# Performance work log

Hardware: AMD Instinct MI355X
Metric: run time of the kernel (lower is better)

## Reference

```python
"""Hybrid chunk-causal streaming-encoder block (Griffin-style gated parallel merge).

One pre-norm residual layer with two parallel token mixers fed by ONE combined input projection:
  A: multi-head latent attention (low-rank q / kv latents, decoupled shared rotary key), dense chunk-causal.
  B: DSA-style sparse attention: a lightweight ReLU indexer scores keys, each query keeps top-k admissible
     keys, gathers them and attends with a T5 relative-position bias.
Each branch output is multiplied by its own SiLU gate path (Mamba-style widening), projected to D_MODEL,
weighted by a per-channel sigmoid gate computed from the normalised input, summed, and passed through one
output projection. Final RMSNorm.

Input  x: (BATCH, SEQ, D_MODEL) float32 (+ weights, see setup_inputs)
Output   : (BATCH, SEQ, D_MODEL)
"""
import jax, jax.numpy as jnp
from jax import lax
import numpy as np

D_MODEL = 1024
BATCH = 4
SEQ = 8192
DEPTH = 1

CHUNK = 64
Q_BLOCK = 128
EPS = 1e-6
MLA_HEADS = 8
MLA_NOPE = 64
MLA_ROPE = 32
MLA_V = 64
MLA_Q_RANK = 384
MLA_KV_RANK = 256
ROPE_BASE = 10000.0
MLA_WIDTH = MLA_HEADS * MLA_V
DSA_HEADS = 8
DSA_HEAD_DIM = 64
DSA_WIDTH = DSA_HEADS * DSA_HEAD_DIM
IDX_HEADS = 8
IDX_DIM = 32
TOPK_MAX = 256
REL_BUCKETS = 32
REL_MAX_DIST = 128

IN_SPLITS = (MLA_Q_RANK, MLA_KV_RANK, MLA_ROPE, MLA_WIDTH,
             DSA_WIDTH, DSA_WIDTH, DSA_WIDTH, DSA_WIDTH,
             IDX_HEADS * IDX_DIM, IDX_DIM, IDX_HEADS,
             D_MODEL, D_MODEL)
IN_TOTAL = sum(IN_SPLITS)


def rmsnorm(x, g):
    xf = x.astype(jnp.float32)
    y = xf * lax.rsqrt(jnp.mean(xf * xf, axis=-1, keepdims=True) + EPS)
    return (y * g.astype(jnp.float32)).astype(x.dtype)


def rope(x, pos):
    half = x.shape[-1] // 2
    freqs = ROPE_BASE ** (-jnp.arange(half, dtype=jnp.float32) / half)
    ang = pos.astype(jnp.float32)[:, None] * freqs[None, :]
    cos = jnp.cos(ang)[None, :, None, :].astype(x.dtype)
    sin = jnp.sin(ang)[None, :, None, :].astype(x.dtype)
    x1, x2 = x[..., :half], x[..., half:]
    return jnp.concatenate([x1 * cos - x2 * sin, x1 * sin + x2 * cos], axis=-1)


def t5_bucket(rel):
    nb = REL_BUCKETS // 2
    max_exact = nb // 2
    ret = (rel > 0).astype(jnp.int32) * nb
    n = jnp.abs(rel)
    nf = jnp.maximum(n, 1).astype(jnp.float32)
    large = max_exact + (jnp.log(nf / max_exact) / np.log(REL_MAX_DIST / max_exact)
                         * (nb - max_exact)).astype(jnp.int32)
    large = jnp.minimum(large, nb - 1)
    return ret + jnp.where(n < max_exact, n, large)


def to_blocks(a):
    return jnp.moveaxis(a.reshape((a.shape[0], -1, Q_BLOCK) + a.shape[2:]), 1, 0)


def from_blocks(a):
    a = jnp.moveaxis(a, 0, 1)
    return a.reshape((a.shape[0], -1) + a.shape[3:])


def mla_attention(q_nope, q_pe, k_nope, k_pe, v, pos):
    scale = (MLA_NOPE + MLA_ROPE) ** -0.5
    key_chunk = pos // CHUNK

    def block(args):
        qn, qp, qpos = args
        logits = (jnp.einsum('bqhd,bkhd->bhqk', qn, k_nope)
                  + jnp.einsum('bqhr,bkr->bhqk', qp, k_pe))
        logits = logits.astype(jnp.float32) * scale
        mask = key_chunk[None, :] <= (qpos // CHUNK)[:, None]
        logits = jnp.where(mask[None, None], logits, -jnp.inf)
        p = jax.nn.softmax(logits, axis=-1).astype(v.dtype)
        return jnp.einsum('bhqk,bkhd->bqhd', p, v)

    out = lax.map(block, (to_blocks(q_nope), to_blocks(q_pe), pos.reshape(-1, Q_BLOCK)))
    return from_blocks(out)


def dsa_attention(q, k, v, q_idx, k_idx, w_idx, rel_bias, pos, topk):
    scale = DSA_HEAD_DIM ** -0.5
    key_chunk = pos // CHUNK
    gather = jax.vmap(lambda src, ids: src[ids])

    def block(args):
        qb, qi, wi, qpos = args
        qchunk = qpos // CHUNK
        s = jnp.einsum('bqhd,bkd->bqhk', qi, k_idx).astype(jnp.float32) * (IDX_DIM ** -0.5)
        score = jnp.einsum('bqhk,bqh->bqk', jax.nn.relu(s),
                           wi.astype(jnp.float32) * (IDX_HEADS ** -0.5))
        admissible = key_chunk[None, :] <= qchunk[:, None]
        score = jnp.where(admissible[None], score, -jnp.inf)
        _, idx = lax.top_k(score, topk)
        valid = (idx // CHUNK) <= qchunk[None, :, None]
        k_sel = gather(k, idx)
        v_sel = gather(v, idx)
        logits = jnp.einsum('bqhd,bqkhd->bhqk', qb, k_sel).astype(jnp.float32) * scale
        bias = rel_bias[t5_bucket(idx - qpos[None, :, None])]
        logits = logits + jnp.transpose(bias, (0, 3, 1, 2)).astype(jnp.float32)
        logits = jnp.where(valid[:, None], logits, -jnp.inf)
        p = jax.nn.softmax(logits, axis=-1).astype(v.dtype)
        return jnp.einsum('bhqk,bqkhd->bqhd', p, v_sel)

    out = lax.map(block, (to_blocks(q), to_blocks(q_idx), to_blocks(w_idx),
                          pos.reshape(-1, Q_BLOCK)))
    return from_blocks(out)


def setup_inputs(seed: int = 0) -> dict:
    key = jax.random.key(seed)
    ks = jax.random.split(key, 13)

    def dense(k, shape):
        return jax.random.normal(k, shape, jnp.float32) * shape[-2] ** -0.5

    def gain(k, shape):
        return 1.0 + 0.05 * jax.random.normal(k, shape, jnp.float32)

    return {
        'x': jax.random.normal(ks[0], (BATCH, SEQ, D_MODEL), jnp.float32),
        'norm_g': gain(ks[1], (DEPTH, D_MODEL)),
        'w_in': dense(ks[2], (DEPTH, D_MODEL, IN_TOTAL)),
        'g_q_lat': gain(ks[3], (DEPTH, MLA_Q_RANK)),
        'w_uq': dense(ks[4], (DEPTH, MLA_Q_RANK, MLA_HEADS * (MLA_NOPE + MLA_ROPE))),
        'g_kv_lat': gain(ks[5], (DEPTH, MLA_KV_RANK)),
        'w_ukv': dense(ks[6], (DEPTH, MLA_KV_RANK, MLA_HEADS * (MLA_NOPE + MLA_V))),
        'w_o_a': dense(ks[7], (DEPTH, MLA_WIDTH, D_MODEL)),
        'w_o_b': dense(ks[8], (DEPTH, DSA_WIDTH, D_MODEL)),
        'w_out': dense(ks[9], (DEPTH, D_MODEL, D_MODEL)),
        'rel_bias': 0.5 * jax.random.normal(ks[10], (REL_BUCKETS, DSA_HEADS), jnp.float32),
        'final_g': gain(ks[11], (D_MODEL,)),
    }


def reference(x, norm_g, w_in, g_q_lat, w_uq, g_kv_lat, w_ukv, w_o_a, w_o_b, w_out,
              rel_bias, final_g):
    B, S, _ = x.shape
    pos = jnp.arange(S, dtype=jnp.int32)
    topk = min(TOPK_MAX, S // 4)
    cuts = np.cumsum(IN_SPLITS)[:-1].tolist()
    for l in range(DEPTH):
        h = rmsnorm(x, norm_g[l])
        (q_lat, c_kv, k_rope, z_a, q_b, k_b, v_b, z_b,
         q_idx, k_idx, w_idx, gate_a, gate_b) = jnp.split(h @ w_in[l], cuts, axis=-1)

        q = (rmsnorm(q_lat, g_q_lat[l]) @ w_uq[l]).reshape(B, S, MLA_HEADS, MLA_NOPE + MLA_ROPE)
        q_nope, q_pe = q[..., :MLA_NOPE], rope(q[..., MLA_NOPE:], pos)
        kv = (rmsnorm(c_kv, g_kv_lat[l]) @ w_ukv[l]).reshape(B, S, MLA_HEADS, MLA_NOPE + MLA_V)
        k_nope, v_a = kv[..., :MLA_NOPE], kv[..., MLA_NOPE:]
        k_pe = rope(k_rope[:, :, None, :], pos)[:, :, 0, :]
        y_a = mla_attention(q_nope, q_pe, k_nope, k_pe, v_a, pos).reshape(B, S, MLA_WIDTH)
        y_a = y_a * jax.nn.silu(z_a)

        y_b = dsa_attention(q_b.reshape(B, S, DSA_HEADS, DSA_HEAD_DIM),
                            k_b.reshape(B, S, DSA_HEADS, DSA_HEAD_DIM),
                            v_b.reshape(B, S, DSA_HEADS, DSA_HEAD_DIM),
                            q_idx.reshape(B, S, IDX_HEADS, IDX_DIM), k_idx, w_idx,
                            rel_bias, pos, topk).reshape(B, S, DSA_WIDTH)
        y_b = y_b * jax.nn.silu(z_b)

        merged = (jax.nn.sigmoid(gate_a) * (y_a @ w_o_a[l])
                  + jax.nn.sigmoid(gate_b) * (y_b @ w_o_b[l]))
        x = x + merged @ w_out[l]
    return rmsnorm(x, final_g)
```

## Files before the change

kernel.hip:

```cpp
#include <hip/hip_runtime.h>
#include <stdint.h>
#include <stdio.h>

namespace pg8 {
#define PG8_LAS __attribute__((address_space(3)))
typedef unsigned short bf16_t;
typedef short bf16x8 __attribute__((ext_vector_type(8)));
typedef float f32x4 __attribute__((ext_vector_type(4)));
typedef unsigned u32x4 __attribute__((ext_vector_type(4)));
constexpr int BM = 256, BK = 64, HALF = 128, HTB = HALF * BK * 2  , STAGE_BYTES = 8 * HTB, NXCD = 8, WGM = 8;

__host__ __device__ __forceinline__ int lds_byte(int r, int c) { const int st = (r >> 4) * 2 + (c >> 5), rr = r & 15, cc = c & 31, ob = rr * 64 + cc * 2; return st * 1024 + (ob ^ (((ob >> 9) & 1) << 5)); }
__host__ __device__ __forceinline__ void stage_rc(int b, int& R, int& C) { const int st = b / 1024, sb = b % 1024, swz = sb ^ (((sb >> 9) & 1) << 5); R = (st >> 1) * 16 + swz / 64; C = (st & 1) * 32 + (swz % 64) / 2; }
__host__ __device__ __forceinline__ int perm32(int rho) { const int n = rho >> 4, i = rho & 15; return 8 * (i >> 2) + 4 * n + (i & 3); }

struct Unit { int pm, pn; };
struct Gemm { const bf16_t* A; int lda; const bf16_t* Bt; int M, N, K; };

struct StaticOrder {
    int nM, nN, nwg, G, c;
    __host__ __device__ void init(int M, int N, int G_, int c_) { nM = M / BM; nN = N / BM; nwg = nM * nN; G = G_; c = c_; }
    __host__ __device__ bool next(int i, Unit& u) const {
        const long L = (long)i * G + c; if (L >= nwg) return false;
        int wgid = (int)L; { const int q = nwg / NXCD, r = nwg % NXCD, xcd = wgid % NXCD, off = wgid / NXCD; wgid = (xcd < r ? xcd * (q + 1) : r * (q + 1) + (xcd - r) * q) + off; }
        const int nig = WGM * nN, gid = wgid / nig, fm = gid * WGM, gsz = (nM - fm) < WGM ? (nM - fm) : WGM;
        u.pm = fm + ((wgid % nig) % gsz); u.pn = (wgid % nig) / gsz; return true;
    }
    __device__ __forceinline__ void a_ready(const Unit&) const {}
    __device__ __forceinline__ void done(const Unit&) const {}
};

__device__ __forceinline__ unsigned cvt_pk_bf16(float lo, float hi) { unsigned r; asm volatile("v_cvt_pk_bf16_f32 %0, %1, %2" : "=v"(r) : "v"(lo), "v"(hi)); return r; }
template <class Epi, class Sched, bool ALIGN_EPI = false, bool SP2 = false>
__device__ __forceinline__ void gemm_phase(PG8_LAS unsigned char* lds, const Gemm g, const Sched& S, const Epi& E) {
    int tid_ = threadIdx.x; asm volatile("" : "+v"(tid_));
    const int tid = tid_, wid = __builtin_amdgcn_readfirstlane(tid >> 6), lane = tid & 63, wr = wid >> 2, wc = wid & 3, fr = lane & 15, fq = lane >> 4;
    int K_ = g.K; asm volatile("" : "+s"(K_));
    const int K = K_, nt = K / BK;
    unsigned voffA[2], voffB[2];
#pragma unroll
    for (int i = 0; i < 2; ++i) { int R, C; stage_rc(tid * 16 + i * 8192, R, C); const int Rb = Epi::PERM ? ((R & ~31) + perm32(R & 31)) : R;
        voffA[i] = (unsigned)(R * g.lda + C) * 2u; voffB[i] = (unsigned)(Rb * K + C) * 2u; }
    const size_t kstep = (size_t)(BK * 2);
    const size_t hstepA = (size_t)HALF * g.lda * 2, hstepB = (size_t)HALF * K * 2;
    const size_t tstepA = 2 * hstepA, tstepB = 2 * hstepB;
    const unsigned ldsw = (unsigned)wid * 1024u;
    const int aoff = lds_byte(wr * 64 + fr, fq * 8), boff = lds_byte(wc * 32 + fr, fq * 8);
#define PG8_SA(b, h) (((b) * 2 + (h)) * HTB)
#define PG8_SB(b, h) ((4 + (b) * 2 + (h)) * HTB)
#define PG8_STAGE(bufoff, gbase, voff) do { _Pragma("unroll") for (int _i = 0; _i < 2; ++_i) \
        __builtin_amdgcn_global_load_lds((const unsigned*)((const char*)(gbase) + (voff)[_i]), (PG8_LAS unsigned*)(lds + (bufoff) + ldsw + _i * 8192), 16, 0, 0); } while (0)
#define PG8_LDA(dst, b, h) do { _Pragma("unroll") for (int m = 0; m < 4; ++m) _Pragma("unroll") for (int k = 0; k < 2; ++k) dst[m][k] = *(const PG8_LAS bf16x8*)(lds + PG8_SA(b, h) + aoff + m * 2048 + k * 1024); } while (0)
#define PG8_LDB(dst, b, h) do { _Pragma("unroll") for (int n = 0; n < 2; ++n) _Pragma("unroll") for (int k = 0; k < 2; ++k) dst[n][k] = *(const PG8_LAS bf16x8*)(lds + PG8_SB(b, h) + boff + n * 2048 + k * 1024); } while (0)
#define PG8_MMA(ai, bj, At, Bt) do { __builtin_amdgcn_s_setprio(1); _Pragma("unroll") for (int m = 0; m < 4; ++m) _Pragma("unroll") for (int n = 0; n < 2; ++n) _Pragma("unroll") for (int k = 0; k < 2; ++k) \
        acc[ai][bj][m][n] = __builtin_amdgcn_mfma_f32_16x16x32_bf16(Bt[n][k], At[m][k], acc[ai][bj][m][n], 0, 0, 0); __builtin_amdgcn_s_setprio(0); } while (0)
#define PG8_WAIT_V(n) asm volatile("s_waitcnt vmcnt(" #n ")" ::: "memory")
#define PG8_WAIT_L(n) asm volatile("s_waitcnt lgkmcnt(" #n ")" ::: "memory")
#define PG8_BAR __builtin_amdgcn_s_barrier()
#define PG8_SCHED __builtin_amdgcn_sched_barrier(0)
    Unit cur, nxt; int ui = 0;
    if (!S.next(0, cur)) return;
    f32x4 acc[2][2][4][2];
#pragma unroll
    for (int a = 0; a < 2; ++a)
#pragma unroll
        for (int b = 0; b < 2; ++b)
#pragma unroll
            for (int m = 0; m < 4; ++m)
#pragma unroll
                for (int n = 0; n < 2; ++n) acc[a][b][m][n] = (f32x4){0.f, 0.f, 0.f, 0.f};
    bf16x8 At[4][2], B0[2][2], B1[2][2];
    const char* cA = (const char*)g.A + (size_t)cur.pm * tstepA; const char* cB = (const char*)g.Bt + (size_t)cur.pn * tstepB;
    S.a_ready(cur);
    if constexpr (SP2) {
        PG8_STAGE(PG8_SB(0, 0), cB, voffB); PG8_STAGE(PG8_SB(0, 1), cB + hstepB, voffB); PG8_STAGE(PG8_SA(0, 0), cA, voffA); PG8_STAGE(PG8_SA(0, 1), cA + hstepA, voffA);
        if (wr == 1) PG8_BAR;
        PG8_WAIT_V(2); PG8_BAR;
        PG8_STAGE(PG8_SB(1, 0), cB + kstep, voffB); PG8_STAGE(PG8_SA(1, 0), cA + kstep, voffA); PG8_STAGE(PG8_SB(1, 1), cB + hstepB + kstep, voffB);
        PG8_WAIT_V(6); PG8_BAR;
    } else {
        PG8_STAGE(PG8_SB(0, 0), cB, voffB); PG8_STAGE(PG8_SA(0, 0), cA, voffA); PG8_STAGE(PG8_SB(0, 1), cB + hstepB, voffB); PG8_STAGE(PG8_SA(0, 1), cA + hstepA, voffA);
        if (wr == 1) PG8_BAR;
        PG8_WAIT_V(4); PG8_BAR;
        PG8_STAGE(PG8_SB(1, 0), cB + kstep, voffB); PG8_STAGE(PG8_SA(1, 0), cA + kstep, voffA); PG8_STAGE(PG8_SB(1, 1), cB + hstepB + kstep, voffB);
        PG8_WAIT_V(6); PG8_BAR;
    }
    for (;;) {
        const bool has_next = S.next(ui + 1, nxt);
        const char* nA = has_next ? (const char*)g.A + (size_t)nxt.pm * tstepA : cA; const char* nB = has_next ? (const char*)g.Bt + (size_t)nxt.pn * tstepB : cB;
        for (int t = 0; t < nt; t += 2) {
            const bool last = (t == nt - 2);
            const char* a1 = cA + (size_t)(t + 1) * kstep;
            const char* a2 = last ? nA : cA + (size_t)(t + 2) * kstep; const char* b2 = last ? nB : cB + (size_t)(t + 2) * kstep;
            const char* a3 = a2 + kstep; const char* b3 = b2 + kstep;
            if (last && has_next) S.a_ready(nxt);
            if constexpr (SP2) {
            PG8_LDB(B0, 0, 0); PG8_LDB(B1, 0, 1); PG8_SCHED; PG8_LDA(At, 0, 0); PG8_STAGE(PG8_SA(1, 1), a1 + hstepA, voffA);
            PG8_WAIT_V(8); PG8_WAIT_L(0); PG8_BAR; PG8_MMA(0, 0, At, B0); PG8_MMA(0, 1, At, B1); PG8_BAR; PG8_SCHED;
            PG8_LDA(At, 0, 1); PG8_STAGE(PG8_SB(0, 0), b2, voffB); PG8_STAGE(PG8_SB(0, 1), b2 + hstepB, voffB); PG8_STAGE(PG8_SA(0, 0), a2, voffA);
            PG8_WAIT_V(8); PG8_WAIT_L(0); PG8_BAR; PG8_MMA(1, 0, At, B0); PG8_MMA(1, 1, At, B1); PG8_BAR; PG8_SCHED;
            PG8_LDB(B0, 1, 0); PG8_LDB(B1, 1, 1); PG8_SCHED; PG8_LDA(At, 1, 0); PG8_STAGE(PG8_SA(0, 1), a2 + hstepA, voffA);
            PG8_WAIT_V(8); PG8_WAIT_L(0); PG8_BAR; PG8_MMA(0, 0, At, B0); PG8_MMA(0, 1, At, B1); PG8_BAR; PG8_SCHED;
            PG8_LDA(At, 1, 1); PG8_STAGE(PG8_SB(1, 0), b3, voffB); PG8_STAGE(PG8_SB(1, 1), b3 + hstepB, voffB); PG8_STAGE(PG8_SA(1, 0), a3, voffA);
            PG8_WAIT_V(8); PG8_WAIT_L(0); PG8_BAR; PG8_MMA(1, 0, At, B0); PG8_MMA(1, 1, At, B1); PG8_BAR; PG8_SCHED;
            } else {
            PG8_LDB(B0, 0, 0); PG8_SCHED; PG8_LDA(At, 0, 0); PG8_STAGE(PG8_SA(1, 1), a1 + hstepA, voffA);
            PG8_WAIT_L(8); PG8_BAR; PG8_WAIT_L(0); PG8_MMA(0, 0, At, B0); PG8_BAR; PG8_SCHED;
            PG8_LDB(B1, 0, 1); PG8_STAGE(PG8_SB(0, 0), b2, voffB);
            PG8_BAR; PG8_WAIT_L(0); PG8_MMA(0, 1, At, B1); PG8_BAR;
            PG8_LDA(At, 0, 1); PG8_STAGE(PG8_SA(0, 0), a2, voffA);
            PG8_BAR; PG8_WAIT_L(0); PG8_MMA(1, 0, At, B0); PG8_BAR; PG8_SCHED;
            PG8_STAGE(PG8_SB(0, 1), b2 + hstepB, voffB);
            PG8_WAIT_V(6); PG8_BAR; PG8_MMA(1, 1, At, B1); PG8_BAR;
            PG8_LDB(B0, 1, 0); PG8_SCHED; PG8_LDA(At, 1, 0); PG8_STAGE(PG8_SA(0, 1), a2 + hstepA, voffA);
            PG8_WAIT_L(8); PG8_BAR; PG8_WAIT_L(0); PG8_MMA(0, 0, At, B0); PG8_BAR; PG8_SCHED;
            PG8_LDB(B1, 1, 1); PG8_STAGE(PG8_SB(1, 0), b3, voffB);
            PG8_BAR; PG8_WAIT_L(0); PG8_MMA(0, 1, At, B1); PG8_BAR;
            PG8_LDA(At, 1, 1); PG8_STAGE(PG8_SA(1, 0), a3, voffA);
            PG8_BAR; PG8_WAIT_L(0); PG8_MMA(1, 0, At, B0); PG8_BAR; PG8_SCHED;
            PG8_STAGE(PG8_SB(1, 1), b3 + hstepB, voffB);
            PG8_WAIT_V(6); PG8_BAR; PG8_MMA(1, 1, At, B1); PG8_BAR;
            }
        }
        if constexpr (ALIGN_EPI) { if (wr == 0) PG8_BAR; }
        if constexpr (!Epi::AFTER_DRAIN) { E(acc, cur, wr, wc, fr, fq); S.done(cur); }
        if (!has_next) break;
#pragma unroll
        for (int a = 0; a < 2; ++a)
#pragma unroll
            for (int b = 0; b < 2; ++b)
#pragma unroll
                for (int m = 0; m < 4; ++m)
#pragma unroll
                    for (int n = 0; n < 2; ++n) acc[a][b][m][n] = (f32x4){0.f, 0.f, 0.f, 0.f};
        cur = nxt; cA = nA; cB = nB; ++ui;
        if constexpr (ALIGN_EPI) { if (wr == 1) PG8_BAR; }
    }
    PG8_WAIT_V(0);
    if constexpr (!ALIGN_EPI) { if (wr == 0) PG8_BAR; }
    PG8_BAR;
    if constexpr (Epi::AFTER_DRAIN) { E.fused(acc, cur, wr, wc, fr, fq, lds, wid, lane); S.done(cur); }
#undef PG8_SA
#undef PG8_SB
#undef PG8_STAGE
#undef PG8_LDA
#undef PG8_LDB
#undef PG8_MMA
#undef PG8_WAIT_V
#undef PG8_WAIT_L
#undef PG8_BAR
#undef PG8_SCHED
}
}

typedef unsigned short bf16_t;
typedef float f32x4 __attribute__((ext_vector_type(4)));
typedef unsigned u32x4 __attribute__((ext_vector_type(4)));
#define LAS __attribute__((address_space(3)))
constexpr int NB = 4, S = 8192, DM = 1024, T = NB * S;
constexpr int NIN = 5576;
constexpr int LD1 = 5632;
constexpr int O_QLAT = 0, O_CKV = 384, O_KROPE = 640, O_KIDX = 672, O_WIDX = 704, O_ZA = 768, O_QB = 1280, O_KB = 1792, O_VB = 2304, O_ZB = 2816,
              O_QIDX = 3328, O_GA = 3584, O_GB = 4608;
constexpr size_t MiB = 1u << 20;
constexpr size_t WS_CTL = 0, WS_WUQT = 1 * MiB, WS_WUKVT = 2 * MiB, WS_WOAT = 3 * MiB, WS_WOBT = 4 * MiB, WS_WOUTT = 5 * MiB, WS_ROPE = 7 * MiB,
                 WS_WINT = 8 * MiB, WS_SSQO = 8 * MiB  , WS_SSQLAT = 19 * MiB, WS_KPE = 22 * MiB, WS_KIDX = 24 * MiB, WS_MASK = 26 * MiB,
                 WS_H = 44 * MiB  , WS_Q = 108 * MiB, WS_OUT1 = 156 * MiB, WS_END = 508 * MiB;
constexpr float LOG2E = 1.4426950408889634f;
constexpr float QSCALE_A = 0.10206207261596577f * LOG2E;
constexpr float QSCALE_B = 0.125f * LOG2E;
constexpr int GEMM_LDS = 131072;
constexpr int LDS_BYTES = 147456;

__device__ __forceinline__ float bf2f(bf16_t v) { return __uint_as_float(((unsigned)v) << 16); }
__device__ __forceinline__ bf16_t f2bf(float f) { unsigned u = __float_as_uint(f); return (bf16_t)((u + 0x7fffu + ((u >> 16) & 1u)) >> 16); }
__device__ __forceinline__ unsigned pk2(float lo, float hi) { return (unsigned)f2bf(lo) | ((unsigned)f2bf(hi) << 16); }
__device__ __forceinline__ float bflo(unsigned w) { return __uint_as_float(w << 16); }
__device__ __forceinline__ float bfhi(unsigned w) { return __uint_as_float(w & 0xffff0000u); }
__device__ __forceinline__ float wave_sum(float v) {
#pragma unroll
    for (int o = 1; o < 64; o <<= 1) v += __shfl_xor(v, o);
    return v;
}
__device__ __forceinline__ float sigmoidf_(float x) { return 1.f / (1.f + __expf(-x)); }

struct Ptrs {
    const float *x, *norm_g, *w_in, *g_q, *w_uq, *g_kv, *w_ukv, *w_oa, *w_ob, *w_out, *rel_bias, *final_g;
    float* out; unsigned char* ws;
};

namespace pg8 {
struct EpiIn {
    static constexpr bool PERM = true, AFTER_DRAIN = false;
    bf16_t* O; float* ssq;
    __device__ __forceinline__ void operator()(const f32x4 (&acc)[2][2][4][2], const Unit& u, int wr, int wc, int, int) const {
        int t_ = threadIdx.x; asm volatile("" : "+v"(t_));
        const int fr = t_ & 15, fq = (t_ >> 4) & 3;
        const int row0 = u.pm * BM + wr * 64 + fr;
#pragma unroll
        for (int bj = 0; bj < 2; ++bj) {
            const int g = u.pn * 2 + bj;
            const int col0 = g * 128 + wc * 32 + 8 * fq;
            int op = 0;
            if ((g >= 6 && g <= 9) || (g >= 22 && g <= 25)) op = 1; else if (g >= 28) op = 2; else if (g >= 10 && g <= 13) op = 3; else if (g <= 4) op = 4;
#pragma unroll
            for (int ai = 0; ai < 2; ++ai)
#pragma unroll
                for (int m = 0; m < 4; ++m) {
                    const int row = row0 + ai * HALF + m * 16;
                    f32x4 v0 = acc[ai][bj][m][0], v1 = acc[ai][bj][m][1];
                    if (op == 1) {
#pragma unroll
                        for (int e = 0; e < 4; ++e) { v0[e] = v0[e] * sigmoidf_(v0[e]); v1[e] = v1[e] * sigmoidf_(v1[e]); }
                    } else if (op == 2) {
#pragma unroll
                        for (int e = 0; e < 4; ++e) { v0[e] = sigmoidf_(v0[e]); v1[e] = sigmoidf_(v1[e]); }
                    } else if (op == 3) { v0 = v0 * QSCALE_B; v1 = v1 * QSCALE_B; }
                    else if (op == 4) {
                        float s = (v0[0] * v0[0] + v0[1] * v0[1]) + (v0[2] * v0[2] + v0[3] * v0[3]) + (v1[0] * v1[0] + v1[1] * v1[1]) + (v1[2] * v1[2] + v1[3] * v1[3]);
                        s += __shfl_xor(s, 16); s += __shfl_xor(s, 32);
                        if (fq == 0) ssq[(size_t)row * 20 + g * 4 + wc] = s;
                    }
                    u32x4 w; w.x = cvt_pk_bf16(v0[0], v0[1]); w.y = cvt_pk_bf16(v0[2], v0[3]); w.z = cvt_pk_bf16(v1[0], v1[1]); w.w = cvt_pk_bf16(v1[2], v1[3]);
                    *(u32x4*)(O + (size_t)row * LD1 + col0) = w;
                }
        }
    }
};
struct EpiQ {
    static constexpr bool PERM = true, AFTER_DRAIN = false;
    bf16_t* Q; const float* ssq; const float2* rope;
    __device__ __forceinline__ static f32x4 rope4(f32x4 v, const f32x4 ca, const f32x4 cb, bool first) {
        const float cs[4] = {ca[0], ca[2], cb[0], cb[2]}, sn[4] = {ca[1], ca[3], cb[1], cb[3]};
#pragma unroll
        for (int e = 0; e < 4; ++e) { const float pv = __shfl_xor(v[e], 32); v[e] = first ? (v[e] * cs[e] - pv * sn[e]) : (pv * sn[e] + v[e] * cs[e]); }
        return v;
    }
    __device__ __forceinline__ void operator()(const f32x4 (&acc)[2][2][4][2], const Unit& u, int wr, int wc, int, int) const {
        int t_ = threadIdx.x; asm volatile("" : "+v"(t_));
        const int fr = t_ & 15, fq = (t_ >> 4) & 3;
        const int row0 = u.pm * BM + wr * 64 + fr;
#pragma unroll
        for (int ai = 0; ai < 2; ++ai)
#pragma unroll
            for (int m = 0; m < 4; ++m) {
                const int row = row0 + ai * HALF + m * 16;
                const f32x4* sp = (const f32x4*)(ssq + (size_t)row * 20);
                float tot;
                { const f32x4 s0 = sp[0]; tot = (s0[0] + s0[1]) + (s0[2] + s0[3]); }
                { const f32x4 s1 = sp[1]; tot += (s1[0] + s1[1]) + (s1[2] + s1[3]); }
                { const f32x4 s2 = sp[2]; tot += (s2[0] + s2[1]) + (s2[2] + s2[3]); }
                const float rs = rsqrtf(tot * (1.f / 384.f) + 1e-6f) * QSCALE_A;
                const f32x4* rp = (const f32x4*)(rope + (size_t)(row & (S - 1)) * 16 + 8 * (fq & 1));
#pragma unroll
                for (int bj = 0; bj < 2; ++bj) {
                    const int sl = u.pn * 8 + bj * 4 + wc;
                    f32x4 v0 = acc[ai][bj][m][0] * rs, v1 = acc[ai][bj][m][1] * rs;
                    if (sl % 3 == 2) {
                        v0 = rope4(v0, rp[0], rp[1], fq < 2);
                        v1 = rope4(v1, rp[2], rp[3], fq < 2);
                    }
                    u32x4 w; w.x = cvt_pk_bf16(v0[0], v0[1]); w.y = cvt_pk_bf16(v0[2], v0[3]); w.z = cvt_pk_bf16(v1[0], v1[1]); w.w = cvt_pk_bf16(v1[2], v1[3]);
                    *(u32x4*)(Q + (size_t)row * 768 + sl * 32 + 8 * fq) = w;
                    asm volatile("" ::: "memory");
                }
            }
    }
};
struct EpiKV {
    static constexpr bool PERM = true, AFTER_DRAIN = false;
    bf16_t* KV; const float* ssq;
    __device__ __forceinline__ void operator()(const f32x4 (&acc)[2][2][4][2], const Unit& u, int wr, int wc, int, int) const {
        int t_ = threadIdx.x; asm volatile("" : "+v"(t_));
        const int fr = t_ & 15, fq = (t_ >> 4) & 3;
        const int row0 = u.pm * BM + wr * 64 + fr;
#pragma unroll
        for (int ai = 0; ai < 2; ++ai)
#pragma unroll
            for (int m = 0; m < 4; ++m) {
                const int row = row0 + ai * HALF + m * 16;
                const f32x4* sp = (const f32x4*)(ssq + (size_t)row * 20 + 12);
                const f32x4 s0 = sp[0], s1 = sp[1];
                const float tot = ((s0[0] + s0[1]) + (s0[2] + s0[3])) + ((s1[0] + s1[1]) + (s1[2] + s1[3]));
                const float rs = rsqrtf(tot * (1.f / 256.f) + 1e-6f);
#pragma unroll
                for (int bj = 0; bj < 2; ++bj) {
                    const int col0 = u.pn * BM + bj * HALF + wc * 32 + 8 * fq;
                    const f32x4 v0 = acc[ai][bj][m][0] * rs, v1 = acc[ai][bj][m][1] * rs;
                    u32x4 w; w.x = cvt_pk_bf16(v0[0], v0[1]); w.y = cvt_pk_bf16(v0[2], v0[3]); w.z = cvt_pk_bf16(v1[0], v1[1]); w.w = cvt_pk_bf16(v1[2], v1[3]);
                    *(u32x4*)(KV + (size_t)row * 1024 + col0) = w;
                }
                asm volatile("" ::: "memory");
            }
    }
};
template <bool ADD> struct EpiGate {
    static constexpr bool PERM = true, AFTER_DRAIN = false;
    bf16_t* MG; const bf16_t* O1; int gcol;
    __device__ __forceinline__ void operator()(const f32x4 (&acc)[2][2][4][2], const Unit& u, int wr, int wc, int, int) const {
        int t_ = threadIdx.x; asm volatile("" : "+v"(t_));
        const int fr = t_ & 15, fq = (t_ >> 4) & 3;
        const int row0 = u.pm * BM + wr * 64 + fr;
#pragma unroll
        for (int ai = 0; ai < 2; ++ai)
#pragma unroll
            for (int m = 0; m < 4; ++m) {
                const int row = row0 + ai * HALF + m * 16;
#pragma unroll
                for (int bj = 0; bj < 2; ++bj) {
                    const int col0 = u.pn * BM + bj * HALF + wc * 32 + 8 * fq;
                    const u32x4 gw = *(const u32x4*)(O1 + (size_t)row * LD1 + gcol + col0);
                    f32x4 v0 = acc[ai][bj][m][0], v1 = acc[ai][bj][m][1];
                    v0[0] *= bflo(gw.x); v0[1] *= bfhi(gw.x); v0[2] *= bflo(gw.y); v0[3] *= bfhi(gw.y);
                    v1[0] *= bflo(gw.z); v1[1] *= bfhi(gw.z); v1[2] *= bflo(gw.w); v1[3] *= bfhi(gw.w);
                    u32x4* dst = (u32x4*)(MG + (size_t)row * DM + col0);
                    if (ADD) { const u32x4 pw = *dst;
                        v0[0] += bflo(pw.x); v0[1] += bfhi(pw.x); v0[2] += bflo(pw.y); v0[3] += bfhi(pw.y);
                        v1[0] += bflo(pw.z); v1[1] += bfhi(pw.z); v1[2] += bflo(pw.w); v1[3] += bfhi(pw.w); }
                    u32x4 w; w.x = cvt_pk_bf16(v0[0], v0[1]); w.y = cvt_pk_bf16(v0[2], v0[3]); w.z = cvt_pk_bf16(v1[0], v1[1]); w.w = cvt_pk_bf16(v1[2], v1[3]);
                    *dst = w;
                }
                asm volatile("" ::: "memory");
            }
    }
};
struct EpiOut {
    static constexpr bool PERM = true, AFTER_DRAIN = false;
    const float* x; float* out; float* ssqo;
    __device__ __forceinline__ void operator()(const f32x4 (&acc)[2][2][4][2], const Unit& u, int wr, int wc, int, int) const {
        int t_ = threadIdx.x; asm volatile("" : "+v"(t_));
        const int fr = t_ & 15, fq = (t_ >> 4) & 3;
        const int row0 = u.pm * BM + wr * 64 + fr;
#pragma unroll
        for (int ai = 0; ai < 2; ++ai)
#pragma unroll
            for (int m = 0; m < 4; ++m) {
                const int row = row0 + ai * HALF + m * 16;
#pragma unroll
                for (int bj = 0; bj < 2; ++bj) {
                    const int col0 = u.pn * BM + bj * HALF + wc * 32 + 8 * fq;
                    const f32x4* xp = (const f32x4*)(x + (size_t)row * DM + col0);
                    const f32x4 v0 = acc[ai][bj][m][0] + xp[0], v1 = acc[ai][bj][m][1] + xp[1];
                    f32x4* op = (f32x4*)(out + (size_t)row * DM + col0);
                    op[0] = v0; op[1] = v1;
                    float s = (v0[0] * v0[0] + v0[1] * v0[1]) + (v0[2] * v0[2] + v0[3] * v0[3]) + (v1[0] * v1[0] + v1[1] * v1[1]) + (v1[2] * v1[2] + v1[3] * v1[3]);
                    s += __shfl_xor(s, 16); s += __shfl_xor(s, 32);
                    if (fq == 0) ssqo[(size_t)row * 32 + u.pn * 8 + bj * 4 + wc] = s;
                }
                asm volatile("" ::: "memory");
            }
    }
};
}


namespace att {
typedef short bf16x8 __attribute__((ext_vector_type(8)));
typedef short s16x4 __attribute__((ext_vector_type(4)));
typedef float f32x16 __attribute__((ext_vector_type(16)));
typedef unsigned u32x4 __attribute__((ext_vector_type(4)));
typedef const LAS char* lds_cptr;
constexpr int SLOT_K = 12288, SLOT_V = 8192;
constexpr int L_K = 0, L_V = 2 * SLOT_K, L_WS = L_V + 2 * SLOT_V, L_OST = L_WS + 2048, L_BIAS = L_OST + 8 * 4096, L_END = L_BIAS + 2048;
constexpr float THR = 8.f;
#define MFMA32(a, b, c) __builtin_amdgcn_mfma_f32_32x32x16_bf16(a, b, c, 0, 0, 0)
__device__ __forceinline__ int crow(int r, int hi) { return (r & 3) + 8 * (r >> 2) + 4 * hi; }
__device__ __forceinline__ unsigned cvtpk(float lo, float hi) { unsigned r; asm("v_cvt_pk_bf16_f32 %0, %1, %2" : "=v"(r) : "v"(lo), "v"(hi)); return r; }
__device__ __forceinline__ s16x4 vtr(lds_cptr p) { typedef short v4i16_t __attribute__((ext_vector_type(4))); return __builtin_bit_cast(s16x4, __builtin_amdgcn_ds_read_tr16_b64_v4i16((LAS v4i16_t*)p)); }
#define MX3(a, b, c) __builtin_fmaxf(__builtin_fmaxf((a), (b)), (c))
__device__ __forceinline__ float rowmax(const f32x16& p0, const f32x16& p1) {
    float a = MX3(p0[0], p0[1], p1[0]), b = MX3(p0[2], p0[3], p1[1]); a = MX3(a, p1[2], p1[3]);
#pragma unroll
    for (int r = 4; r < 16; r += 4) { a = MX3(a, p0[r], p0[r + 1]); b = MX3(b, p0[r + 2], p0[r + 3]); a = MX3(a, p1[r], p1[r + 1]); b = MX3(b, p1[r + 2], p1[r + 3]); }
    const float m = __builtin_fmaxf(a, b); auto rr = __builtin_amdgcn_permlane32_swap(__float_as_uint(m), __float_as_uint(m), false, false);
    return __builtin_fmaxf(__uint_as_float(rr[0]), __uint_as_float(rr[1])); }
__device__ __forceinline__ float maskp(float p, unsigned lo, unsigned hi) {
    const unsigned long long mk = ((unsigned long long)hi << 32) | lo; float o;
    asm("v_cndmask_b32_e64 %0, 0, %1, %2" : "=v"(o) : "v"(p), "s"(mk)); return o; }
__host__ __device__ __forceinline__ size_t mask_tile_off(int qt32) { const int J = qt32 >> 1; return (size_t)2 * J * (J + 1) + ((qt32 & 1) ? 2 * (J + 1) : 0); }
constexpr size_t MASK_TILES_PER_BATCH = (size_t)2 * 128 * 129;

struct Tensors {
    const bf16_t* Q; int ldq;
    const bf16_t* K0; int ldk;
    const bf16_t* K1;
    const bf16_t* V; int ldv;
    bf16_t* O; int ldo;
    const unsigned long long* mask;
    const float* rel_bias;
    int hq, hk, hv;
};

template <bool DSA>
__device__ __forceinline__ void unit(int b, int h, int qb, const Tensors& X, LAS unsigned char* lds) {
    constexpr int NDQ = DSA ? 4 : 6;
    int tid_ = threadIdx.x; asm volatile("" : "+v"(tid_));
    const int tid = tid_, lane = tid & 63, r32 = lane & 31, hi = lane >> 5; const int wid = __builtin_amdgcn_readfirstlane(tid >> 6);
    const size_t rowbase = (size_t)b * S; const int q0 = qb * 256, NT = 4 * qb + 4, NTw = 4 * qb + (wid >> 1) + 1;
    LAS float* wsf = (LAS float*)(lds + L_WS) + wid * 64;
    const bf16_t* ksrc = X.K0 + (rowbase + lane) * X.ldk + h * X.hk + wid * 8;
    const bf16_t* ksrc1 = DSA ? nullptr : X.K1 + (rowbase + lane) * 32 + (wid & 3) * 8;
    const bf16_t* vsrc = X.V + (rowbase + 16 * (wid & 3) + (lane >> 2)) * X.ldv + h * X.hv + (wid >> 2) * 32 + (lane & 3) * 8;
    const size_t kstride = (size_t)64 * X.ldk, vstride = (size_t)64 * X.ldv;
    LAS unsigned char* kdst = lds + L_K + wid * 1024; LAS unsigned char* kdst1 = lds + L_K + (8 + (wid & 3)) * 1024; LAS unsigned char* vdst = lds + L_V + wid * 1024;
    u32x4 sk0, sk1 = {}, sv;
#define ATT_LOAD(t) do { sk0 = *(const u32x4*)(ksrc + (size_t)(t) * kstride); if (!DSA && wid < 4) sk1 = *(const u32x4*)(ksrc1 + (size_t)(t) * 64 * 32); \
                         sv = *(const u32x4*)(vsrc + (size_t)(t) * vstride); } while (0)
#define ATT_WRITE(slot) do { *(LAS u32x4*)(kdst + (slot) * SLOT_K + lane * 16) = sk0; if (!DSA && wid < 4) *(LAS u32x4*)(kdst1 + (slot) * SLOT_K + lane * 16) = sk1; \
                             *(LAS u32x4*)(vdst + (slot) * SLOT_V + lane * 16) = sv; } while (0)
    const lds_cptr vp0 = (lds_cptr)lds + L_V + ((lane >> 4) & 1) * 32 + (lane & 3) * 8 + (4 * hi + ((lane & 15) >> 2)) * 64;
    const lds_cptr kp0 = (lds_cptr)lds + L_K + hi * 1024 + r32 * 16;
    ATT_LOAD(0); ATT_WRITE(0);
    bf16x8 qr[NDQ];
    { const bf16_t* Qw = X.Q + (rowbase + q0 + wid * 32 + r32) * X.ldq + h * X.hq + hi * 8;
#pragma unroll
      for (int d0 = 0; d0 < NDQ; ++d0) qr[d0] = *(const bf16x8*)(Qw + d0 * 16); }
    if (DSA) {
        LAS float* tab = (LAS float*)(lds + L_BIAS);
        const float c15 = X.rel_bias[15 * 8 + h];
        for (int e = tid; e < 320; e += 512) {
            const int rel = e - 255, n = rel < 0 ? -rel : rel; int v;
            if (n < 8) v = n; else if (n < 12) v = 8; else if (n < 16) v = 9; else if (n < 23) v = 10; else if (n < 32) v = 11; else if (n < 46) v = 12; else if (n < 64) v = 13; else if (n < 91) v = 14; else v = 15;
            tab[e] = (X.rel_bias[((rel > 0 ? 16 : 0) + v) * 8 + h] - c15) * LOG2E;
        }
    }
    float mhat = 0.f, l_reg = 0.f; f32x16 o0 = {}, o1 = {};
    const int qpos = q0 + wid * 32 + r32;
    for (int t = 0; t < NT; ++t) {
        asm volatile("s_waitcnt vmcnt(0) lgkmcnt(0)\n\ts_barrier" ::: "memory");
        if (t + 1 < NT) ATT_LOAD(t + 1);
        if (t < NTw) {
            const int so_k = (t & 1) * SLOT_K, so_v = (t & 1) * SLOT_V;
            f32x16 c0 = {}, c1 = {};
#pragma unroll
            for (int d0 = 0; d0 < NDQ; ++d0) {
                const bf16x8 k0 = *(const LAS bf16x8*)(kp0 + so_k + d0 * 2048), k1 = *(const LAS bf16x8*)(kp0 + so_k + d0 * 2048 + 512);
                c0 = MFMA32(k0, qr[d0], c0); c1 = MFMA32(k1, qr[d0], c1);
            }
            if (DSA) {
                if (64 * t + 63 - (q0 + wid * 32) > -128) {
                    const LAS float* tab = (const LAS float*)(lds + L_BIAS);
                    const int base = 64 * t + 4 * hi - qpos + 255;
#pragma unroll
                    for (int r = 0; r < 16; ++r) { const int kr = (r & 3) + 8 * (r >> 2); int i0 = base + kr, i1 = base + kr + 32; i0 = i0 < 0 ? 0 : i0; i1 = i1 < 0 ? 0 : i1;
                        c0[r] += tab[i0]; c1[r] += tab[i1]; }
                }
            }
            const float rm = rowmax(c0, c1);
            if (t == 0) mhat = rm;
            else {
                const float grow = rm - mhat;
                if (__any(grow > THR)) {
                    const float dl = __builtin_fmaxf(grow, 0.f); mhat += dl;
                    const float f = __builtin_amdgcn_exp2f(-dl); l_reg *= f;
                    if (hi == 0) wsf[r32] = f;
                    asm volatile("s_waitcnt lgkmcnt(0)" ::: "memory");
#pragma unroll
                    for (int r = 0; r < 16; ++r) { const float fr = wsf[crow(r, hi)]; o0[r] *= fr; o1[r] *= fr; }
                }
            }
            const float nm = -mhat;
#pragma unroll
            for (int r = 0; r < 16; ++r) { c0[r] = __builtin_amdgcn_exp2f(c0[r] + nm); c1[r] = __builtin_amdgcn_exp2f(c1[r] + nm); }
            if (DSA) {
                const int qt32 = qb * 8 + wid;
                const unsigned* mt = (const unsigned*)((const unsigned short*)X.mask + ((size_t)b * MASK_TILES_PER_BATCH + mask_tile_off(qt32)) * 64) + (size_t)t * 64;
                const unsigned mw = mt[lane];
#pragma unroll
                for (int r = 0; r < 16; ++r) { c0[r] = ((mw >> r) & 1u) ? c0[r] : 0.f; c1[r] = ((mw >> (16 + r)) & 1u) ? c1[r] : 0.f; }
            }
            float sacc = 0.f;
#pragma unroll
            for (int r = 0; r < 16; ++r) sacc += c0[r] + c1[r];
            l_reg += sacc;
            u32x4 pw0 = {cvtpk(c0[0], c0[1]), cvtpk(c0[2], c0[3]), cvtpk(c0[4], c0[5]), cvtpk(c0[6], c0[7])};
            u32x4 pw1 = {cvtpk(c0[8], c0[9]), cvtpk(c0[10], c0[11]), cvtpk(c0[12], c0[13]), cvtpk(c0[14], c0[15])};
            u32x4 pw2 = {cvtpk(c1[0], c1[1]), cvtpk(c1[2], c1[3]), cvtpk(c1[4], c1[5]), cvtpk(c1[6], c1[7])};
            u32x4 pw3 = {cvtpk(c1[8], c1[9]), cvtpk(c1[10], c1[11]), cvtpk(c1[12], c1[13]), cvtpk(c1[14], c1[15])};
            const lds_cptr vp = vp0 + so_v;
#define ATT_VFR(i) ({ const s16x4 lo_ = vtr(vp + (((i) >> 2) * 4096 + ((i) & 3) * 1024)), hi_ = vtr(vp + (((i) >> 2) * 4096 + ((i) & 3) * 1024 + 512)); \
                      (bf16x8){lo_[0], lo_[1], lo_[2], lo_[3], hi_[0], hi_[1], hi_[2], hi_[3]}; })
            o0 = MFMA32(__builtin_bit_cast(bf16x8, pw0), ATT_VFR(0), o0); o1 = MFMA32(__builtin_bit_cast(bf16x8, pw0), ATT_VFR(4), o1);
            o0 = MFMA32(__builtin_bit_cast(bf16x8, pw1), ATT_VFR(1), o0); o1 = MFMA32(__builtin_bit_cast(bf16x8, pw1), ATT_VFR(5), o1);
            o0 = MFMA32(__builtin_bit_cast(bf16x8, pw2), ATT_VFR(2), o0); o1 = MFMA32(__builtin_bit_cast(bf16x8, pw2), ATT_VFR(6), o1);
            o0 = MFMA32(__builtin_bit_cast(bf16x8, pw3), ATT_VFR(3), o0); o1 = MFMA32(__builtin_bit_cast(bf16x8, pw3), ATT_VFR(7), o1);
        }
        if (t + 1 < NT) ATT_WRITE((t + 1) & 1);
    }
    { auto rr = __builtin_amdgcn_permlane32_swap(__float_as_uint(l_reg), __float_as_uint(l_reg), false, false); l_reg = __uint_as_float(rr[0]) + __uint_as_float(rr[1]); }
    if (hi == 0) wsf[32 + r32] = l_reg;
    asm volatile("s_waitcnt lgkmcnt(0)" ::: "memory");
    LAS bf16_t* stg = (LAS bf16_t*)(lds + L_OST) + wid * 2048;
#pragma unroll
    for (int r = 0; r < 16; ++r) { const int orow = crow(r, hi); const float rli = __builtin_amdgcn_rcpf(wsf[32 + orow]);
        stg[orow * 64 + r32] = f2bf(o0[r] * rli); stg[orow * 64 + 32 + r32] = f2bf(o1[r] * rli); }
    asm volatile("s_waitcnt lgkmcnt(0)" ::: "memory");
    bf16_t* Ow = X.O + (rowbase + q0 + wid * 32) * X.ldo + h * 64;
#pragma unroll
    for (int i = 0; i < 4; ++i) { const int row = i * 8 + (lane >> 3), ch = lane & 7;
        const u32x4 ov = *(const LAS u32x4*)(stg + row * 64 + ch * 8); u32x4* gp = (u32x4*)(Ow + (size_t)row * X.ldo + ch * 8); const u32x4 gv = *gp;
        u32x4 res; res.x = pk2(bflo(ov.x) * bflo(gv.x), bfhi(ov.x) * bfhi(gv.x)); res.y = pk2(bflo(ov.y) * bflo(gv.y), bfhi(ov.y) * bfhi(gv.y));
        res.z = pk2(bflo(ov.z) * bflo(gv.z), bfhi(ov.z) * bfhi(gv.z)); res.w = pk2(bflo(ov.w) * bflo(gv.w), bfhi(ov.w) * bfhi(gv.w)); *gp = res; }
    asm volatile("s_waitcnt vmcnt(0) lgkmcnt(0)\n\ts_barrier" ::: "memory");
#undef ATT_LOAD
#undef ATT_WRITE
#undef ATT_VFR
}

template <bool DSA>
__device__ __forceinline__ void phase(const Tensors& X, LAS unsigned char* lds, int G, int bid) {
    for (int p = bid; p < 512; p += G) {
        const int x = p & 7, kk = p >> 3, bh = x + 8 * (kk >> 4), j = kk & 15;
#pragma unroll 1
        for (int u2 = 0; u2 < 2; ++u2) unit<DSA>(bh >> 3, bh & 7, u2 ? 31 - j : j, X, lds);
    }
}
}

namespace idx {
typedef short bf16x8 __attribute__((ext_vector_type(8)));
typedef float f32x16 __attribute__((ext_vector_type(16)));
constexpr int HROW = 257;
constexpr int L_HIST = 0, L_PFX = 32 * HROW * 4, L_NEED = L_PFX + 128, L_END = L_NEED + 128;
__device__ __forceinline__ unsigned f2key(float f) { const unsigned u = __float_as_uint(f); return (u & 0x80000000u) ? ~u : (u | 0x80000000u); }

__device__ __forceinline__ void score_tile(float (&acc)[16], const bf16_t* __restrict__ kidx_tile, int r32, int hi, const bf16x8 (&qf)[8][2], const float (&wv)[8]) {
    const bf16x8 k0 = *(const bf16x8*)(kidx_tile + r32 * 32 + hi * 8), k1 = *(const bf16x8*)(kidx_tile + r32 * 32 + 16 + hi * 8);
#pragma unroll
    for (int r = 0; r < 16; ++r) acc[r] = 0.f;
#pragma unroll
    for (int h = 0; h < 8; ++h) {
        f32x16 c = __builtin_amdgcn_mfma_f32_32x32x16_bf16(k0, qf[h][0], (f32x16){}, 0, 0, 0);
        c = __builtin_amdgcn_mfma_f32_32x32x16_bf16(k1, qf[h][1], c, 0, 0, 0);
#pragma unroll
        for (int r = 0; r < 16; ++r) { acc[r] = __builtin_fmaf(__builtin_fmaxf(c[r], 0.f), wv[h], acc[r]); asm volatile("" : "+v"(acc[r])); }
        if (h & 1) __builtin_amdgcn_sched_barrier(0);
    }
}

__device__ __forceinline__ void unit(int b, int qt, const bf16_t* __restrict__ O1, const bf16_t* __restrict__ KIDX, unsigned* __restrict__ MASK, LAS unsigned char* lds) {
    int tid_ = threadIdx.x; asm volatile("" : "+v"(tid_));
    const int tid = tid_, lane = tid & 63, r32 = lane & 31, hi = lane >> 5; const int wid = __builtin_amdgcn_readfirstlane(tid >> 6);
    const size_t rowbase = (size_t)b * S; const int nkt = 2 * ((qt >> 1) + 1);
    LAS unsigned* hist = (LAS unsigned*)(lds + L_HIST); LAS unsigned* spfx = (LAS unsigned*)(lds + L_PFX); LAS int* sneed = (LAS int*)(lds + L_NEED);
    bf16x8 qf[8][2]; float wv[8];
    { const bf16_t* qrow = O1 + (rowbase + qt * 32 + r32) * LD1;
#pragma unroll
      for (int h = 0; h < 8; ++h) { qf[h][0] = *(const bf16x8*)(qrow + O_QIDX + 32 * h + hi * 8); qf[h][1] = *(const bf16x8*)(qrow + O_QIDX + 32 * h + 16 + hi * 8); }
      const u32x4 ww = *(const u32x4*)(qrow + O_WIDX);
      const float sc = 0.35355339059327373f * 0.17677669529663687f;
      wv[0] = bflo(ww.x) * sc; wv[1] = bfhi(ww.x) * sc; wv[2] = bflo(ww.y) * sc; wv[3] = bfhi(ww.y) * sc; wv[4] = bflo(ww.z) * sc; wv[5] = bfhi(ww.z) * sc; wv[6] = bflo(ww.w) * sc; wv[7] = bfhi(ww.w) * sc; }
    const bf16_t* kbase = KIDX + rowbase * 32;
    unsigned tau = 0u;
    if (nkt * 32 > 256) {
        if (tid < 32) { spfx[tid] = 0u; sneed[tid] = 256; }
        for (int pass = 0; pass < 4; ++pass) {
            for (int e = tid; e < 32 * HROW; e += 512) hist[e] = 0u;
            asm volatile("s_waitcnt lgkmcnt(0)\n\ts_barrier" ::: "memory");
            const unsigned pfx = spfx[r32]; const int sh_bin = 24 - 8 * pass;
            for (int kt = wid; kt < nkt; kt += 8) {
                float acc[16]; score_tile(acc, kbase + (size_t)kt * 32 * 32, r32, hi, qf, wv);
#pragma unroll
                for (int r = 0; r < 16; ++r) {
                    const unsigned key = f2key(acc[r]);
                    const bool match = (pass == 0) || ((key >> (sh_bin + 8)) == pfx);
                    if (match) __hip_atomic_fetch_add(hist + r32 * HROW + ((key >> sh_bin) & 255u), 1u, __ATOMIC_RELAXED, __HIP_MEMORY_SCOPE_WORKGROUP);
                }
            }
            asm volatile("s_waitcnt lgkmcnt(0)\n\ts_barrier" ::: "memory");
#pragma unroll 1
            for (int qi = 0; qi < 4; ++qi) {
                const int q = wid * 4 + qi; const LAS unsigned* hr = hist + q * HROW + 4 * lane;
                const int c0 = (int)hr[0], c1 = (int)hr[1], c2 = (int)hr[2], c3 = (int)hr[3];
                const int c = (c0 + c1) + (c2 + c3);
                int sfx = c;
#pragma unroll
                for (int d = 1; d < 64; d <<= 1) { const int o = __shfl_down(sfx, d); sfx += (lane + d < 64) ? o : 0; }
                const int above = sfx - c, need = sneed[q];
                if (sfx >= need && above < need) {
                    int run = above, bstar, nn;
                    if (run + c3 >= need) { bstar = 3; nn = need - run; }
                    else { run += c3; if (run + c2 >= need) { bstar = 2; nn = need - run; }
                    else { run += c2; if (run + c1 >= need) { bstar = 1; nn = need - run; }
                    else { run += c1; bstar = 0; nn = need - run; } } }
                    spfx[q] = (spfx[q] << 8) | (unsigned)(4 * lane + bstar); sneed[q] = nn;
                }
            }
            asm volatile("s_waitcnt lgkmcnt(0)\n\ts_barrier" ::: "memory");
        }
        tau = spfx[r32];
    }
    unsigned short* mbase = (unsigned short*)MASK + ((size_t)b * att::MASK_TILES_PER_BATCH + att::mask_tile_off(qt)) * 64;
    for (int kt = wid; kt < nkt; kt += 8) {
        float acc[16]; score_tile(acc, kbase + (size_t)kt * 32 * 32, r32, hi, qf, wv);
        unsigned bits = 0u;
#pragma unroll
        for (int r = 0; r < 16; ++r) bits |= (f2key(acc[r]) >= tau) ? (1u << r) : 0u;
        mbase[(size_t)(kt >> 1) * 128 + lane * 2 + (kt & 1)] = (unsigned short)bits;
    }
    asm volatile("s_waitcnt lgkmcnt(0)\n\ts_barrier" ::: "memory");
}

__device__ __forceinline__ void phase(const bf16_t* O1, const bf16_t* KIDX, unsigned* MASK, LAS unsigned char* lds, int G, int bid) {
    for (int p = bid; p < 512; p += G) {
        const int b = p & 3, j = p >> 2;
#pragma unroll 1
        for (int u2 = 0; u2 < 2; ++u2) unit(b, u2 ? 255 - j : j, O1, KIDX, MASK, lds);
    }
}
}
struct Frame { LAS unsigned char* lds; int tid, lane, wave, G, bid; Ptrs p; };

__device__ __forceinline__ int win_dest_row(int n) {
    if (n < 672) return n;
    if (n < 3488) return n + 96;
    if (n < 3528) return n - 3488 + 672;
    return n + 56;
}
template <bool MAP>
__device__ __forceinline__ void transpose_item(const float* __restrict__ W, int K, int N, bf16_t* __restrict__ WT, const float* __restrict__ gk, LAS float* scr, int item, int lane) {
    const int nblk = (N + 31) / 32, kb = item / nblk, nb = item % nblk, k0 = 64 * kb, n0 = 32 * nb;
    const int nn = n0 + (lane & 31);
#pragma unroll 8
    for (int i = 0; i < 32; ++i) { const int kk = 2 * i + (lane >> 5); float v = 0.f; if (nn < N) v = W[(size_t)(k0 + kk) * N + nn]; if (gk) v *= gk[k0 + kk]; scr[kk * 33 + (lane & 31)] = v; }
    asm volatile("s_waitcnt lgkmcnt(0)" ::: "memory");
    const int c = lane & 7;
#pragma unroll
    for (int j = 0; j < 4; ++j) { const int n = (lane >> 3) + 8 * j; const LAS float* s = scr + (8 * c) * 33 + n;
        u32x4 o; o.x = pk2(s[0 * 33], s[1 * 33]); o.y = pk2(s[2 * 33], s[3 * 33]); o.z = pk2(s[4 * 33], s[5 * 33]); o.w = pk2(s[6 * 33], s[7 * 33]);
        if (n0 + n < N) { const int dr = MAP ? win_dest_row(n0 + n) : (n0 + n); *(u32x4*)(WT + (size_t)dr * K + k0 + 8 * c) = o; } }
    asm volatile("s_waitcnt lgkmcnt(0)" ::: "memory");
}

__device__ __forceinline__ void phase0(Frame& F) {
    unsigned char* ws = F.p.ws;
    LAS float* scr = (LAS float*)(F.lds + F.wave * 16384);
    const int gw = F.bid * 8 + F.wave, NGW = F.G * 8;
    constexpr int I_IN = 16 * 175, I_UQ = 6 * 24, I_UKV = 4 * 32, I_OA = 8 * 32, I_OB = 8 * 32, I_OUT = 16 * 32;
    constexpr int NITEMS = I_IN + I_UQ + I_UKV + I_OA + I_OB + I_OUT;
    for (int it = gw; it < NITEMS; it += NGW) {
        int r = it;
        if (r < I_IN) { transpose_item<true>(F.p.w_in, 1024, NIN, (bf16_t*)(ws + WS_WINT), nullptr, scr, r, F.lane); continue; } r -= I_IN;
        if (r < I_UQ) { transpose_item<false>(F.p.w_uq, 384, 768, (bf16_t*)(ws + WS_WUQT), F.p.g_q, scr, r, F.lane); continue; } r -= I_UQ;
        if (r < I_UKV) { transpose_item<false>(F.p.w_ukv, 256, 1024, (bf16_t*)(ws + WS_WUKVT), F.p.g_kv, scr, r, F.lane); continue; } r -= I_UKV;
        if (r < I_OA) { transpose_item<false>(F.p.w_oa, 512, 1024, (bf16_t*)(ws + WS_WOAT), nullptr, scr, r, F.lane); continue; } r -= I_OA;
        if (r < I_OB) { transpose_item<false>(F.p.w_ob, 512, 1024, (bf16_t*)(ws + WS_WOBT), nullptr, scr, r, F.lane); continue; } r -= I_OB;
        transpose_item<false>(F.p.w_out, 1024, 1024, (bf16_t*)(ws + WS_WOUTT), nullptr, scr, r, F.lane);
    }
    { const int gt = F.bid * 512 + F.tid; if (gt < 7168) ((u32x4*)(ws + WS_WINT + (size_t)712 * 1024 * 2))[gt] = (u32x4){0u, 0u, 0u, 0u}; }
    for (int e = F.bid * 512 + F.tid; e < S * 16; e += F.G * 512) {
        const int pos = e >> 4, i = e & 15;
        const float freq = powf(10000.f, -(float)i / 16.f); const float ang = (float)pos * freq;
        ((float2*)(ws + WS_ROPE))[e] = make_float2(cosf(ang), sinf(ang));
    }
    bf16_t* H = (bf16_t*)(ws + WS_H);
    for (int row = gw; row < T; row += NGW) {
        const f32x4* xr = (const f32x4*)(F.p.x + (size_t)row * DM);
        f32x4 v[4]; float s = 0.f;
#pragma unroll
        for (int j = 0; j < 4; ++j) { v[j] = xr[F.lane + 64 * j]; s += (v[j][0] * v[j][0] + v[j][1] * v[j][1]) + (v[j][2] * v[j][2] + v[j][3] * v[j][3]); }
        s = wave_sum(s);
        const float r = rsqrtf(s * (1.f / DM) + 1e-6f);
#pragma unroll
        for (int j = 0; j < 4; ++j) {
            const f32x4 gg = ((const f32x4*)F.p.norm_g)[F.lane + 64 * j];
            uint2 o; o.x = pk2(v[j][0] * r * gg[0], v[j][1] * r * gg[1]); o.y = pk2(v[j][2] * r * gg[2], v[j][3] * r * gg[3]);
            ((uint2*)(H + (size_t)row * DM))[F.lane + 64 * j] = o;
        }
    }
}

__device__ __forceinline__ void phase1(Frame& F) {
    unsigned char* ws = F.p.ws;
    pg8::Gemm g{(const bf16_t*)(ws + WS_H), DM, (const bf16_t*)(ws + WS_WINT), T, LD1, DM};
    pg8::StaticOrder So; So.init(T, LD1, F.G, F.bid);
    pg8::EpiIn E{(bf16_t*)(ws + WS_OUT1), (float*)(ws + WS_SSQLAT)};
    pg8::gemm_phase<pg8::EpiIn, pg8::StaticOrder, true, true>(F.lds, g, So, E);
}

__device__ __forceinline__ void phase1b(Frame& F) {
    unsigned char* ws = F.p.ws;
    const bf16_t* O1 = (const bf16_t*)(ws + WS_OUT1);
    {
        bf16_t* KPE = (bf16_t*)(ws + WS_KPE); bf16_t* KIDX = (bf16_t*)(ws + WS_KIDX); const float2* rope = (const float2*)(ws + WS_ROPE);
        for (int e = F.bid * 512 + F.tid; e < T * 16; e += F.G * 512) {
            const int m = e >> 4, i = e & 15; const bf16_t* src = O1 + (size_t)m * LD1;
            const float2 cs = rope[(size_t)(m & (S - 1)) * 16 + i];
            const float x1 = bf2f(src[O_KROPE + i]), x2 = bf2f(src[O_KROPE + 16 + i]);
            KPE[(size_t)m * 32 + i] = f2bf(x1 * cs.x - x2 * cs.y); KPE[(size_t)m * 32 + 16 + i] = f2bf(x1 * cs.y + x2 * cs.x);
            KIDX[(size_t)m * 32 + i] = src[O_KIDX + i]; KIDX[(size_t)m * 32 + 16 + i] = src[O_KIDX + 16 + i];
        }
    }
    {
        pg8::Gemm g{O1 + O_QLAT, LD1, (const bf16_t*)(ws + WS_WUQT), T, 768, 384};
        pg8::StaticOrder So; So.init(T, 768, F.G, F.bid);
        pg8::EpiQ E{(bf16_t*)(ws + WS_Q), (const float*)(ws + WS_SSQLAT), (const float2*)(ws + WS_ROPE)};
        pg8::gemm_phase<pg8::EpiQ, pg8::StaticOrder, true, true>(F.lds, g, So, E);
    }
    {
        pg8::Gemm g{O1 + O_CKV, LD1, (const bf16_t*)(ws + WS_WUKVT), T, 1024, 256};
        pg8::StaticOrder So; So.init(T, 1024, F.G, F.bid);
        pg8::EpiKV E{(bf16_t*)(ws + WS_H), (const float*)(ws + WS_SSQLAT)};
        pg8::gemm_phase<pg8::EpiKV, pg8::StaticOrder, true, true>(F.lds, g, So, E);
    }
}

__device__ __forceinline__ void phase4ab(Frame& F) {
    unsigned char* ws = F.p.ws;
    const bf16_t* O1 = (const bf16_t*)(ws + WS_OUT1); bf16_t* MG = (bf16_t*)(ws + WS_H);
    {
        pg8::Gemm g{O1 + O_ZA, LD1, (const bf16_t*)(ws + WS_WOAT), T, 1024, 512};
        pg8::StaticOrder So; So.init(T, 1024, F.G, F.bid);
        pg8::EpiGate<false> E{MG, O1, O_GA};
        pg8::gemm_phase<pg8::EpiGate<false>, pg8::StaticOrder, true, true>(F.lds, g, So, E);
    }
    {
        pg8::Gemm g{O1 + O_ZB, LD1, (const bf16_t*)(ws + WS_WOBT), T, 1024, 512};
        pg8::StaticOrder So; So.init(T, 1024, F.G, F.bid);
        pg8::EpiGate<true> E{MG, O1, O_GB};
        pg8::gemm_phase<pg8::EpiGate<true>, pg8::StaticOrder, true, true>(F.lds, g, So, E);
    }
}

__device__ __forceinline__ void phase4c(Frame& F) {
    unsigned char* ws = F.p.ws;
    pg8::Gemm g{(const bf16_t*)(ws + WS_H), DM, (const bf16_t*)(ws + WS_WOUTT), T, 1024, 1024};
    pg8::StaticOrder So; So.init(T, 1024, F.G, F.bid);
    pg8::EpiOut E{F.p.x, F.p.out, (float*)(ws + WS_SSQO)};
    pg8::gemm_phase<pg8::EpiOut, pg8::StaticOrder, true, true>(F.lds, g, So, E);
}

__device__ __forceinline__ void phase5(Frame& F) {
    const float* ssqo = (const float*)(F.p.ws + WS_SSQO);
    const int gw = F.bid * 8 + F.wave, NGW = F.G * 8;
    for (int row = gw; row < T; row += NGW) {
        float s = (F.lane < 32) ? ssqo[(size_t)row * 32 + F.lane] : 0.f;
        s = wave_sum(s);
        const float r = rsqrtf(s * (1.f / DM) + 1e-6f);
        f32x4* xr = (f32x4*)(F.p.out + (size_t)row * DM);
#pragma unroll
        for (int j = 0; j < 4; ++j) { const f32x4 gg = ((const f32x4*)F.p.final_g)[F.lane + 64 * j]; xr[F.lane + 64 * j] = xr[F.lane + 64 * j] * r * gg; }
    }
}

__device__ __forceinline__ void phase_mla(Frame& F) {
    unsigned char* ws = F.p.ws;
    att::Tensors X{};
    X.Q = (const bf16_t*)(ws + WS_Q); X.ldq = 768; X.hq = 96;
    X.K0 = (const bf16_t*)(ws + WS_H); X.ldk = 1024; X.hk = 128; X.K1 = (const bf16_t*)(ws + WS_KPE);
    X.V = (const bf16_t*)(ws + WS_H) + 64; X.ldv = 1024; X.hv = 128;
    X.O = (bf16_t*)(ws + WS_OUT1) + O_ZA; X.ldo = LD1; X.mask = nullptr; X.rel_bias = nullptr;
    att::phase<false>(X, F.lds, F.G, F.bid);
}
__device__ __forceinline__ void phase_dsa(Frame& F) {
    unsigned char* ws = F.p.ws; bf16_t* O1 = (bf16_t*)(ws + WS_OUT1);
    att::Tensors X{};
    X.Q = O1 + O_QB; X.ldq = LD1; X.hq = 64;
    X.K0 = O1 + O_KB; X.ldk = LD1; X.hk = 64; X.K1 = nullptr;
    X.V = O1 + O_VB; X.ldv = LD1; X.hv = 64;
    X.O = O1 + O_ZB; X.ldo = LD1; X.mask = (const unsigned long long*)(ws + WS_MASK); X.rel_bias = F.p.rel_bias;
    att::phase<true>(X, F.lds, F.G, F.bid);
}

__device__ __forceinline__ void phase_idx(Frame& F) {
    unsigned char* ws = F.p.ws;
    idx::phase((const bf16_t*)(ws + WS_OUT1), (const bf16_t*)(ws + WS_KIDX), (unsigned*)(ws + WS_MASK), F.lds, F.G, F.bid);
}

__global__ void __launch_bounds__(64) k_mla(Ptrs p) {
    __shared__ float Ks[32][96];
    __shared__ float Vs[32][64];
    const bf16_t* Q = (const bf16_t*)(p.ws + WS_Q); const bf16_t* KV = (const bf16_t*)(p.ws + WS_H); const bf16_t* KPE = (const bf16_t*)(p.ws + WS_KPE);
    bf16_t* O1 = (bf16_t*)(p.ws + WS_OUT1);
    const int c = blockIdx.x, h = blockIdx.y, b = blockIdx.z, t = threadIdx.x;
    const size_t m = (size_t)b * S + c * 64 + t;
    float q[96], o[64];
#pragma unroll
    for (int d = 0; d < 96; ++d) q[d] = bf2f(Q[m * 768 + h * 96 + d]);
#pragma unroll
    for (int d = 0; d < 64; ++d) o[d] = 0.f;
    float mx = -INFINITY, l = 0.f;
    const int nkeys = (c + 1) * 64;
    for (int k0 = 0; k0 < nkeys; k0 += 32) {
        __syncthreads();
        for (int e = t; e < 32 * 96; e += 64) {
            const int j = e / 96, d = e % 96; const size_t n = (size_t)b * S + k0 + j;
            Ks[j][d] = (d < 64) ? bf2f(KV[n * 1024 + h * 128 + d]) : bf2f(KPE[n * 32 + (d - 64)]);
        }
        for (int e = t; e < 32 * 64; e += 64) { const int j = e >> 6, d = e & 63; const size_t n = (size_t)b * S + k0 + j; Vs[j][d] = bf2f(KV[n * 1024 + h * 128 + 64 + d]); }
        __syncthreads();
        for (int j = 0; j < 32; ++j) {
            float s = 0.f;
#pragma unroll
            for (int d = 0; d < 96; ++d) s = fmaf(q[d], Ks[j][d], s);
            const float mn = fmaxf(mx, s), al = exp2f(mx - mn), pp = exp2f(s - mn);
            l = l * al + pp; mx = mn;
#pragma unroll
            for (int d = 0; d < 64; ++d) o[d] = fmaf(pp, Vs[j][d], o[d] * al);
        }
    }
    const float li = 1.f / l;
#pragma unroll
    for (int d = 0; d < 64; ++d) { bf16_t* zp = O1 + m * LD1 + O_ZA + h * 64 + d; *zp = f2bf(o[d] * li * bf2f(*zp)); }
}

__device__ __forceinline__ unsigned f2key(float f) { const unsigned u = __float_as_uint(f); return (u & 0x80000000u) ? ~u : (u | 0x80000000u); }
__device__ __forceinline__ int t5_bucket(int rel) {
    const int n = rel < 0 ? -rel : rel; const int r = rel > 0 ? 16 : 0;
    int v;
    if (n < 8) v = n;
    else { v = 8 + (int)(logf((float)n / 8.f) / 2.772588722239781f * 8.f); if (v > 15) v = 15; }
    return r + v;
}
__global__ void __launch_bounds__(256) k_dsa(Ptrs p) {
    __shared__ float sc[8192];
    __shared__ float lg[8][256];
    __shared__ float qi[8][32];
    __shared__ float qb[512];
    __shared__ float wv[8];
    __shared__ float linv[8];
    __shared__ int sel[256];
    __shared__ int red[8];
    __shared__ int cnt_s;
    bf16_t* O1 = (bf16_t*)(p.ws + WS_OUT1); const bf16_t* KIDX = (const bf16_t*)(p.ws + WS_KIDX);
    const int tid = threadIdx.x, lane = tid & 63, wid = tid >> 6;
    const int m = blockIdx.x, b = m >> 13, qpos = m & (S - 1);
    const size_t mb = (size_t)b * S;
    const bf16_t* prow = O1 + (size_t)m * LD1;
    qi[tid >> 5][tid & 31] = bf2f(prow[O_QIDX + tid]);
    qb[tid] = bf2f(prow[O_QB + tid]); qb[tid + 256] = bf2f(prow[O_QB + tid + 256]);
    if (tid < 8) wv[tid] = bf2f(prow[O_WIDX + tid]) * 0.35355339059327373f;
    if (tid == 0) cnt_s = 0;
    __syncthreads();
    const int nkeys = ((qpos >> 6) + 1) * 64;
    for (int k = tid; k < nkeys; k += 256) {
        const bf16_t* kp = KIDX + (mb + k) * 32;
        float kf[32];
#pragma unroll
        for (int d = 0; d < 32; ++d) kf[d] = bf2f(kp[d]);
        float score = 0.f;
#pragma unroll 1
        for (int h = 0; h < 8; ++h) {
            float s = 0.f;
#pragma unroll
            for (int d = 0; d < 32; ++d) s = fmaf(qi[h][d], kf[d], s);
            s *= 0.17677669529663687f;
            score += fmaxf(s, 0.f) * wv[h];
        }
        sc[k] = score;
    }
    __syncthreads();
    int nsel;
    if (nkeys <= 256) {
        nsel = nkeys;
        if (tid < nkeys) sel[tid] = tid;
    } else {
        unsigned th = 0u;
        for (int bit = 31; bit >= 0; --bit) {
            const unsigned tt = th | (1u << bit);
            int c = 0;
            for (int k = tid; k < nkeys; k += 256) c += (f2key(sc[k]) >= tt) ? 1 : 0;
#pragma unroll
            for (int o = 1; o < 64; o <<= 1) c += __shfl_xor(c, o);
            if (lane == 0) red[wid] = c;
            __syncthreads();
            const int tot = red[0] + red[1] + red[2] + red[3];
            __syncthreads();
            if (tot >= 256) th = tt;
        }
        int cg = 0, ce = 0;
        for (int k = tid; k < nkeys; k += 256) { const unsigned kk = f2key(sc[k]); cg += (kk > th) ? 1 : 0; ce += (kk == th) ? 1 : 0; }
#pragma unroll
        for (int o = 1; o < 64; o <<= 1) { cg += __shfl_xor(cg, o); ce += __shfl_xor(ce, o); }
        if (lane == 0) { red[wid] = cg; red[4 + wid] = ce; }
        __syncthreads();
        const int totg = red[0] + red[1] + red[2] + red[3], tote = red[4] + red[5] + red[6] + red[7];
        const int need = 256 - totg;
        for (int k = tid; k < nkeys; k += 256) {
            const unsigned kk = f2key(sc[k]);
            if (kk > th || (kk == th && tote == need)) { const int pp = atomicAdd(&cnt_s, 1); sel[pp] = k; }
        }
        __syncthreads();
        if (tote != need && tid == 0) {
            int pp = cnt_s, left = need;
            for (int k = 0; k < nkeys && left > 0; ++k) if (f2key(sc[k]) == th) { sel[pp++] = k; --left; }
        }
        nsel = 256;
    }
    __syncthreads();
    if (tid < nsel) {
        const int key = sel[tid];
        const bf16_t* kp = O1 + (mb + key) * LD1 + O_KB;
        const int bk = t5_bucket(key - qpos);
#pragma unroll 1
        for (int h = 0; h < 8; ++h) {
            float s = 0.f;
#pragma unroll 1
            for (int d8 = 0; d8 < 8; ++d8) {
                const uint4 kv = *(const uint4*)(kp + h * 64 + d8 * 8);
                const unsigned w[4] = {kv.x, kv.y, kv.z, kv.w};
#pragma unroll
                for (int e = 0; e < 4; ++e) {
                    s = fmaf(qb[h * 64 + d8 * 8 + 2 * e], bflo(w[e]), s);
                    s = fmaf(qb[h * 64 + d8 * 8 + 2 * e + 1], bfhi(w[e]), s);
                }
            }
            lg[h][tid] = s + p.rel_bias[bk * 8 + h] * LOG2E;
        }
    }
    __syncthreads();
    {
        const int h = tid >> 5, i = tid & 31;
        float mxv = -INFINITY;
        for (int j = i; j < nsel; j += 32) mxv = fmaxf(mxv, lg[h][j]);
#pragma unroll
        for (int o = 1; o < 32; o <<= 1) mxv = fmaxf(mxv, __shfl_xor(mxv, o));
        float sm = 0.f;
        for (int j = i; j < nsel; j += 32) { const float pp = exp2f(lg[h][j] - mxv); lg[h][j] = pp; sm += pp; }
#pragma unroll
        for (int o = 1; o < 32; o <<= 1) sm += __shfl_xor(sm, o);
        if (i == 0) linv[h] = 1.f / sm;
    }
    __syncthreads();
    {
        const int h = tid >> 5, d2 = (tid & 31) * 2;
        float a0 = 0.f, a1 = 0.f;
        for (int j = 0; j < nsel; ++j) {
            const float pp = lg[h][j];
            const unsigned vv = *(const unsigned*)(O1 + (mb + sel[j]) * LD1 + O_VB + h * 64 + d2);
            a0 = fmaf(pp, bflo(vv), a0); a1 = fmaf(pp, bfhi(vv), a1);
        }
        bf16_t* zp = O1 + (size_t)m * LD1 + O_ZB + h * 64 + d2;
        zp[0] = f2bf(a0 * linv[h] * bf2f(zp[0]));
        zp[1] = f2bf(a1 * linv[h] * bf2f(zp[1]));
    }
}

#define PHASE_KERNEL(name, body) \
__global__ void __launch_bounds__(512, 2) name(Ptrs p) { \
    extern __shared__ __attribute__((aligned(16))) unsigned char lds_raw[]; \
    Frame F; F.lds = (LAS unsigned char*)lds_raw; F.tid = threadIdx.x; F.lane = F.tid & 63; F.wave = __builtin_amdgcn_readfirstlane(F.tid >> 6); \
    F.G = gridDim.x; F.bid = blockIdx.x; F.p = p; body(F); }
PHASE_KERNEL(k_p0, phase0)
PHASE_KERNEL(k_p1, phase1)
PHASE_KERNEL(k_p1b, phase1b)
PHASE_KERNEL(k_p4ab, phase4ab)
PHASE_KERNEL(k_p4c, phase4c)
PHASE_KERNEL(k_p5, phase5)
PHASE_KERNEL(k_mla2, phase_mla)
PHASE_KERNEL(k_idx, phase_idx)
PHASE_KERNEL(k_dsa2, phase_dsa)

extern "C" void kernel_launch(void* const* d_in, const int* in_sizes, int n_in, void* d_out, int out_size, void* d_ws, size_t ws_size, hipStream_t stream) {
    static int grid = 0;
    if (grid == 0) {
        if (ws_size < WS_END) { fprintf(stderr, "kernel_launch: workspace too small: %zu < %zu\n", ws_size, (size_t)WS_END); grid = -1; return; }
        int dev = 0, cus = 0;
        if (hipGetDevice(&dev) != hipSuccess || hipDeviceGetAttribute(&cus, hipDeviceAttributeMultiprocessorCount, dev) != hipSuccess) { grid = -1; return; }
        const void* ks[9] = {(const void*)k_p0, (const void*)k_p1, (const void*)k_p1b, (const void*)k_p4ab, (const void*)k_p4c, (const void*)k_p5, (const void*)k_mla2, (const void*)k_idx, (const void*)k_dsa2};
        for (int i = 0; i < 9; ++i) if (hipFuncSetAttribute(ks[i], hipFuncAttributeMaxDynamicSharedMemorySize, LDS_BYTES) != hipSuccess) { fprintf(stderr, "hipFuncSetAttribute failed\n"); grid = -1; return; }
        grid = cus;
    }
    if (grid < 0) return;
    Ptrs p{};
    p.x = (const float*)d_in[0]; p.norm_g = (const float*)d_in[1]; p.w_in = (const float*)d_in[2]; p.g_q = (const float*)d_in[3]; p.w_uq = (const float*)d_in[4];
    p.g_kv = (const float*)d_in[5]; p.w_ukv = (const float*)d_in[6]; p.w_oa = (const float*)d_in[7]; p.w_ob = (const float*)d_in[8]; p.w_out = (const float*)d_in[9];
    p.rel_bias = (const float*)d_in[10]; p.final_g = (const float*)d_in[11]; p.out = (float*)d_out; p.ws = (unsigned char*)d_ws;
    hipLaunchKernelGGL(k_p0, dim3(grid), dim3(512), LDS_BYTES, stream, p);
    hipLaunchKernelGGL(k_p1, dim3(grid), dim3(512), LDS_BYTES, stream, p);
    hipLaunchKernelGGL(k_p1b, dim3(grid), dim3(512), LDS_BYTES, stream, p);
    hipLaunchKernelGGL(k_mla2, dim3(grid), dim3(512), LDS_BYTES, stream, p);
    hipLaunchKernelGGL(k_idx, dim3(grid), dim3(512), LDS_BYTES, stream, p);
    hipLaunchKernelGGL(k_dsa2, dim3(grid), dim3(512), LDS_BYTES, stream, p);
    hipLaunchKernelGGL(k_p4ab, dim3(grid), dim3(512), LDS_BYTES, stream, p);
    hipLaunchKernelGGL(k_p4c, dim3(grid), dim3(512), LDS_BYTES, stream, p);
    hipLaunchKernelGGL(k_p5, dim3(grid), dim3(512), LDS_BYTES, stream, p);
}
```

Baseline: 2.630 ms.

## Fuse phase kernels into cooperative megakernel and rework indexer top-k selection

Replaces the nine separate phase launches with one cooperative persistent kernel. Phases are separated by grid.sync or a custom XCD barrier, removing launch gaps and tail effects between phases. The indexer is reworked with a three-pass radix histogram (wider bins, candidate lists, per-wave key ranges, software-pipelined K loads) and an abs-plus-linear identity for ReLU scoring. The attention inner loop preloads K and V fragments, and waves 4-7 get raised priority. Also adds PROBE_DUP duplication hooks and cheaper sigmoid and bf16-convert intrinsics. The cost is more complex synchronisation and a dependence on cooperative-launch occupancy.

```diff
diff --git a/kernel.hip b/kernel.hip
--- a/kernel.hip
+++ b/kernel.hip
@@ -1,7 +1,11 @@
 #include <hip/hip_runtime.h>
+#include <hip/hip_cooperative_groups.h>
 #include <stdint.h>
 #include <stdio.h>
 
+#ifndef PROBE_DUP
+#define PROBE_DUP -1
+#endif
 namespace pg8 {
 #define PG8_LAS __attribute__((address_space(3)))
 typedef unsigned short bf16_t;
@@ -30,7 +34,9 @@
     __device__ __forceinline__ void done(const Unit&) const {}
 };
 
-__device__ __forceinline__ unsigned cvt_pk_bf16(float lo, float hi) { unsigned r; asm volatile("v_cvt_pk_bf16_f32 %0, %1, %2" : "=v"(r) : "v"(lo), "v"(hi)); return r; }
+typedef __bf16 bf16x2_t __attribute__((ext_vector_type(2)));
+typedef float f32x2_t __attribute__((ext_vector_type(2)));
+__device__ __forceinline__ unsigned cvt_pk_bf16(float lo, float hi) { const f32x2_t v = {lo, hi}; return __builtin_bit_cast(unsigned, __builtin_convertvector(v, bf16x2_t)); }
 template <class Epi, class Sched, bool ALIGN_EPI = false, bool SP2 = false>
 __device__ __forceinline__ void gemm_phase(PG8_LAS unsigned char* lds, const Gemm g, const Sched& S, const Epi& E) {
     int tid_ = threadIdx.x; asm volatile("" : "+v"(tid_));
@@ -182,7 +188,7 @@
     for (int o = 1; o < 64; o <<= 1) v += __shfl_xor(v, o);
     return v;
 }
-__device__ __forceinline__ float sigmoidf_(float x) { return 1.f / (1.f + __expf(-x)); }
+__device__ __forceinline__ float sigmoidf_(float x) { return __builtin_amdgcn_rcpf(1.f + __builtin_amdgcn_exp2f(-LOG2E * x)); }
 
 struct Ptrs {
     const float *x, *norm_g, *w_in, *g_q, *w_uq, *g_kv, *w_ukv, *w_oa, *w_ob, *w_out, *rel_bias, *final_g;
@@ -365,7 +371,9 @@
 constexpr float THR = 8.f;
 #define MFMA32(a, b, c) __builtin_amdgcn_mfma_f32_32x32x16_bf16(a, b, c, 0, 0, 0)
 __device__ __forceinline__ int crow(int r, int hi) { return (r & 3) + 8 * (r >> 2) + 4 * hi; }
-__device__ __forceinline__ unsigned cvtpk(float lo, float hi) { unsigned r; asm("v_cvt_pk_bf16_f32 %0, %1, %2" : "=v"(r) : "v"(lo), "v"(hi)); return r; }
+typedef __bf16 bf16x2_t __attribute__((ext_vector_type(2)));
+typedef float f32x2_t __attribute__((ext_vector_type(2)));
+__device__ __forceinline__ unsigned cvtpk(float lo, float hi) { const f32x2_t v = {lo, hi}; return __builtin_bit_cast(unsigned, __builtin_convertvector(v, bf16x2_t)); }
 __device__ __forceinline__ s16x4 vtr(lds_cptr p) { typedef short v4i16_t __attribute__((ext_vector_type(4))); return __builtin_bit_cast(s16x4, __builtin_amdgcn_ds_read_tr16_b64_v4i16((LAS v4i16_t*)p)); }
 #define MX3(a, b, c) __builtin_fmaxf(__builtin_fmaxf((a), (b)), (c))
 __device__ __forceinline__ float rowmax(const f32x16& p0, const f32x16& p1) {
@@ -392,7 +400,7 @@
 };
 
 template <bool DSA>
-__device__ __forceinline__ void unit(int b, int h, int qb, const Tensors& X, LAS unsigned char* lds) {
+__device__ __forceinline__ void unit(int b, int h, int qb, const Tensors& X, LAS unsigned char* lds, bool dry) {
     constexpr int NDQ = DSA ? 4 : 6;
     int tid_ = threadIdx.x; asm volatile("" : "+v"(tid_));
     const int tid = tid_, lane = tid & 63, r32 = lane & 31, hi = lane >> 5; const int wid = __builtin_amdgcn_readfirstlane(tid >> 6);
@@ -425,6 +433,7 @@
         }
     }
     float mhat = 0.f, l_reg = 0.f; f32x16 o0 = {}, o1 = {};
+    if (wid >= 4) __builtin_amdgcn_s_setprio(1);
     const int qpos = q0 + wid * 32 + r32;
     for (int t = 0; t < NT; ++t) {
         asm volatile("s_waitcnt vmcnt(0) lgkmcnt(0)\n\ts_barrier" ::: "memory");
@@ -432,11 +441,16 @@
         if (t < NTw) {
             const int so_k = (t & 1) * SLOT_K, so_v = (t & 1) * SLOT_V;
             f32x16 c0 = {}, c1 = {};
-#pragma unroll
-            for (int d0 = 0; d0 < NDQ; ++d0) {
-                const bf16x8 k0 = *(const LAS bf16x8*)(kp0 + so_k + d0 * 2048), k1 = *(const LAS bf16x8*)(kp0 + so_k + d0 * 2048 + 512);
-                c0 = MFMA32(k0, qr[d0], c0); c1 = MFMA32(k1, qr[d0], c1);
-            }
+            bf16x8 kf[2 * NDQ];
+#pragma unroll
+            for (int d0 = 0; d0 < NDQ; ++d0) { kf[2 * d0] = *(const LAS bf16x8*)(kp0 + so_k + d0 * 2048); kf[2 * d0 + 1] = *(const LAS bf16x8*)(kp0 + so_k + d0 * 2048 + 512); }
+#pragma unroll
+            for (int d0 = 0; d0 < NDQ; ++d0) { c0 = MFMA32(kf[2 * d0], qr[d0], c0); c1 = MFMA32(kf[2 * d0 + 1], qr[d0], c1); }
+            const lds_cptr vp = vp0 + so_v;
+            bf16x8 vf[8];
+#pragma unroll
+            for (int i = 0; i < 8; ++i) { const s16x4 lo_ = vtr(vp + ((i >> 2) * 4096 + (i & 3) * 1024)), hi_ = vtr(vp + ((i >> 2) * 4096 + (i & 3) * 1024 + 512));
+                vf[i] = (bf16x8){lo_[0], lo_[1], lo_[2], lo_[3], hi_[0], hi_[1], hi_[2], hi_[3]}; }
             if (DSA) {
                 if (64 * t + 63 - (q0 + wid * 32) > -128) {
                     const LAS float* tab = (const LAS float*)(lds + L_BIAS);
@@ -477,16 +491,14 @@
             u32x4 pw1 = {cvtpk(c0[8], c0[9]), cvtpk(c0[10], c0[11]), cvtpk(c0[12], c0[13]), cvtpk(c0[14], c0[15])};
             u32x4 pw2 = {cvtpk(c1[0], c1[1]), cvtpk(c1[2], c1[3]), cvtpk(c1[4], c1[5]), cvtpk(c1[6], c1[7])};
             u32x4 pw3 = {cvtpk(c1[8], c1[9]), cvtpk(c1[10], c1[11]), cvtpk(c1[12], c1[13]), cvtpk(c1[14], c1[15])};
-            const lds_cptr vp = vp0 + so_v;
-#define ATT_VFR(i) ({ const s16x4 lo_ = vtr(vp + (((i) >> 2) * 4096 + ((i) & 3) * 1024)), hi_ = vtr(vp + (((i) >> 2) * 4096 + ((i) & 3) * 1024 + 512)); \
-                      (bf16x8){lo_[0], lo_[1], lo_[2], lo_[3], hi_[0], hi_[1], hi_[2], hi_[3]}; })
-            o0 = MFMA32(__builtin_bit_cast(bf16x8, pw0), ATT_VFR(0), o0); o1 = MFMA32(__builtin_bit_cast(bf16x8, pw0), ATT_VFR(4), o1);
-            o0 = MFMA32(__builtin_bit_cast(bf16x8, pw1), ATT_VFR(1), o0); o1 = MFMA32(__builtin_bit_cast(bf16x8, pw1), ATT_VFR(5), o1);
-            o0 = MFMA32(__builtin_bit_cast(bf16x8, pw2), ATT_VFR(2), o0); o1 = MFMA32(__builtin_bit_cast(bf16x8, pw2), ATT_VFR(6), o1);
-            o0 = MFMA32(__builtin_bit_cast(bf16x8, pw3), ATT_VFR(3), o0); o1 = MFMA32(__builtin_bit_cast(bf16x8, pw3), ATT_VFR(7), o1);
+            o0 = MFMA32(__builtin_bit_cast(bf16x8, pw0), vf[0], o0); o1 = MFMA32(__builtin_bit_cast(bf16x8, pw0), vf[4], o1);
+            o0 = MFMA32(__builtin_bit_cast(bf16x8, pw1), vf[1], o0); o1 = MFMA32(__builtin_bit_cast(bf16x8, pw1), vf[5], o1);
+            o0 = MFMA32(__builtin_bit_cast(bf16x8, pw2), vf[2], o0); o1 = MFMA32(__builtin_bit_cast(bf16x8, pw2), vf[6], o1);
+            o0 = MFMA32(__builtin_bit_cast(bf16x8, pw3), vf[3], o0); o1 = MFMA32(__builtin_bit_cast(bf16x8, pw3), vf[7], o1);
         }
         if (t + 1 < NT) ATT_WRITE((t + 1) & 1);
     }
+    __builtin_amdgcn_s_setprio(0);
     { auto rr = __builtin_amdgcn_permlane32_swap(__float_as_uint(l_reg), __float_as_uint(l_reg), false, false); l_reg = __uint_as_float(rr[0]) + __uint_as_float(rr[1]); }
     if (hi == 0) wsf[32 + r32] = l_reg;
     asm volatile("s_waitcnt lgkmcnt(0)" ::: "memory");
@@ -500,106 +512,200 @@
     for (int i = 0; i < 4; ++i) { const int row = i * 8 + (lane >> 3), ch = lane & 7;
         const u32x4 ov = *(const LAS u32x4*)(stg + row * 64 + ch * 8); u32x4* gp = (u32x4*)(Ow + (size_t)row * X.ldo + ch * 8); const u32x4 gv = *gp;
         u32x4 res; res.x = pk2(bflo(ov.x) * bflo(gv.x), bfhi(ov.x) * bfhi(gv.x)); res.y = pk2(bflo(ov.y) * bflo(gv.y), bfhi(ov.y) * bfhi(gv.y));
-        res.z = pk2(bflo(ov.z) * bflo(gv.z), bfhi(ov.z) * bfhi(gv.z)); res.w = pk2(bflo(ov.w) * bflo(gv.w), bfhi(ov.w) * bfhi(gv.w)); *gp = res; }
+        res.z = pk2(bflo(ov.z) * bflo(gv.z), bfhi(ov.z) * bfhi(gv.z)); res.w = pk2(bflo(ov.w) * bflo(gv.w), bfhi(ov.w) * bfhi(gv.w)); if (!dry) *gp = res; }
     asm volatile("s_waitcnt vmcnt(0) lgkmcnt(0)\n\ts_barrier" ::: "memory");
 #undef ATT_LOAD
 #undef ATT_WRITE
-#undef ATT_VFR
 }
 
 template <bool DSA>
-__device__ __forceinline__ void phase(const Tensors& X, LAS unsigned char* lds, int G, int bid) {
+__device__ __forceinline__ void phase(const Tensors& X, LAS unsigned char* lds, int G, int bid, bool dry = false) {
     for (int p = bid; p < 512; p += G) {
         const int x = p & 7, kk = p >> 3, bh = x + 8 * (kk >> 4), j = kk & 15;
 #pragma unroll 1
-        for (int u2 = 0; u2 < 2; ++u2) unit<DSA>(bh >> 3, bh & 7, u2 ? 31 - j : j, X, lds);
-    }
-}
-}
+        for (int u2 = 0; u2 < 2; ++u2) unit<DSA>(bh >> 3, bh & 7, u2 ? 31 - j : j, X, lds, dry);
+    }
+}
+}
+
 
 namespace idx {
 typedef short bf16x8 __attribute__((ext_vector_type(8)));
 typedef float f32x16 __attribute__((ext_vector_type(16)));
-constexpr int HROW = 257;
-constexpr int L_HIST = 0, L_PFX = 32 * HROW * 4, L_NEED = L_PFX + 128, L_END = L_NEED + 128;
+constexpr int HROW = 1025;
+constexpr int LCAP = 32;
+constexpr int L_HIST = 0, L_PFX = 32 * HROW * 4, L_NEED = L_PFX + 128, L_LCNT = L_NEED + 128, L_LIST = L_LCNT + 128, L_END = L_LIST + 32 * LCAP * 4;
 __device__ __forceinline__ unsigned f2key(float f) { const unsigned u = __float_as_uint(f); return (u & 0x80000000u) ? ~u : (u | 0x80000000u); }
 
-__device__ __forceinline__ void score_tile(float (&acc)[16], const bf16_t* __restrict__ kidx_tile, int r32, int hi, const bf16x8 (&qf)[8][2], const float (&wv)[8]) {
-    const bf16x8 k0 = *(const bf16x8*)(kidx_tile + r32 * 32 + hi * 8), k1 = *(const bf16x8*)(kidx_tile + r32 * 32 + 16 + hi * 8);
-#pragma unroll
-    for (int r = 0; r < 16; ++r) acc[r] = 0.f;
-#pragma unroll
-    for (int h = 0; h < 8; ++h) {
-        f32x16 c = __builtin_amdgcn_mfma_f32_32x32x16_bf16(k0, qf[h][0], (f32x16){}, 0, 0, 0);
-        c = __builtin_amdgcn_mfma_f32_32x32x16_bf16(k1, qf[h][1], c, 0, 0, 0);
-#pragma unroll
-        for (int r = 0; r < 16; ++r) { acc[r] = __builtin_fmaf(__builtin_fmaxf(c[r], 0.f), wv[h], acc[r]); asm volatile("" : "+v"(acc[r])); }
-        if (h & 1) __builtin_amdgcn_sched_barrier(0);
-    }
-}
+struct QOps { bf16x8 qf[8][2]; bf16x8 qb[2][2]; float wv[8]; };
+__device__ __forceinline__ void score_tile(float (&acc)[16], const bf16x8 k0, const bf16x8 k1, const QOps& Q) {
+#define IDX_HEAD(h) ({ f32x16 c_ = __builtin_amdgcn_mfma_f32_32x32x16_bf16(k0, Q.qf[h][0], (f32x16){}, 0, 0, 0); __builtin_amdgcn_mfma_f32_32x32x16_bf16(k1, Q.qf[h][1], c_, 0, 0, 0); })
+#define IDX_ACC(h, c) do { _Pragma("unroll") for (int r = 0; r < 16; ++r) { acc[r] = __builtin_fmaf(Q.wv[h], __builtin_fabsf(c[r]), acc[r]); asm volatile("" : "+v"(acc[r])); } } while (0)
+    f32x16 cA = IDX_HEAD(0);
+    f32x16 lin = __builtin_amdgcn_mfma_f32_32x32x16_bf16(k0, Q.qb[0][0], (f32x16){}, 0, 0, 0);
+    lin = __builtin_amdgcn_mfma_f32_32x32x16_bf16(k1, Q.qb[0][1], lin, 0, 0, 0);
+    lin = __builtin_amdgcn_mfma_f32_32x32x16_bf16(k0, Q.qb[1][0], lin, 0, 0, 0);
+    lin = __builtin_amdgcn_mfma_f32_32x32x16_bf16(k1, Q.qb[1][1], lin, 0, 0, 0);
+    f32x16 cB = IDX_HEAD(1);
+#pragma unroll
+    for (int r = 0; r < 16; ++r) acc[r] = lin[r];
+    __builtin_amdgcn_sched_barrier(0);
+#pragma unroll
+    for (int hp = 0; hp < 4; ++hp) {
+        f32x16 nA, nB;
+        if (hp < 3) nA = IDX_HEAD(2 * hp + 2);
+        IDX_ACC(2 * hp, cA);
+        __builtin_amdgcn_sched_barrier(0);
+        if (hp < 3) nB = IDX_HEAD(2 * hp + 3);
+        IDX_ACC(2 * hp + 1, cB);
+        __builtin_amdgcn_sched_barrier(0);
+        if (hp < 3) { cA = nA; cB = nB; }
+    }
+#undef IDX_HEAD
+#undef IDX_ACC
+}
+#define IDX_KLOAD(k0, k1, kt) do { const bf16_t* kp_ = kbase + (size_t)(kt) * 1024 + r32 * 32 + hi * 8; k0 = *(const bf16x8*)kp_; k1 = *(const bf16x8*)(kp_ + 16); } while (0)
+
+struct PassCtx { const bf16_t* kbase; LAS unsigned* hrow; LAS unsigned* lcnt_q; LAS unsigned* blist_q; unsigned short* mbase; unsigned pfx; int lane, r32, hi, ktb, kte; };
+template <int PASS>
+__device__ __forceinline__ void pass_tile(const PassCtx& C, const bf16x8 k0, const bf16x8 k1, const QOps& Q, int kt) {
+    constexpr int SH_BIN = (PASS == 0) ? 21 : ((PASS == 1) ? 10 : 0), SH_PFX = (PASS == 1) ? 21 : 10; constexpr unsigned BMASK = (PASS == 2) ? 1023u : 2047u;
+    float acc[16]; score_tile(acc, k0, k1, Q);
+    unsigned bits = 0u, anym = 0u; unsigned keys[16];
+#pragma unroll
+    for (int r = 0; r < 16; ++r) {
+        const unsigned key = f2key(acc[r]), up = key >> SH_PFX, bin = (key >> SH_BIN) & BMASK; keys[r] = key;
+        const bool match = (PASS == 0) || (up == C.pfx);
+        if (match) __hip_atomic_fetch_add(C.hrow + (bin >> 1), 1u << ((bin & 1u) * 16u), __ATOMIC_RELAXED, __HIP_MEMORY_SCOPE_WORKGROUP);
+        if (PASS == 2) { bits |= (up > C.pfx) ? (1u << r) : 0u; anym |= match ? 1u : 0u; }
+    }
+    if (PASS == 2) {
+        C.mbase[(size_t)(kt >> 1) * 128 + C.lane * 2 + (kt & 1)] = (unsigned short)bits;
+        if (__any(anym)) {
+#pragma unroll
+            for (int r = 0; r < 16; ++r) if ((keys[r] >> 10) == C.pfx) {
+                const unsigned sl = __hip_atomic_fetch_add(C.lcnt_q, 1u, __ATOMIC_RELAXED, __HIP_MEMORY_SCOPE_WORKGROUP);
+                if (sl < (unsigned)LCAP) C.blist_q[sl] = (keys[r] & 1023u) | ((unsigned)r << 10) | ((unsigned)C.lane << 14) | ((unsigned)kt << 20);
+            }
+        }
+    }
+}
+#define IDX_KLOADC(k0, k1, kt) do { const bf16_t* kp_ = C.kbase + (size_t)(kt) * 1024 + C.r32 * 32 + C.hi * 8; k0 = *(const bf16x8*)kp_; k1 = *(const bf16x8*)(kp_ + 16); } while (0)
+template <int PASS>
+__device__ __forceinline__ void pass_loop(const PassCtx& C, const QOps& Q) {
+    bf16x8 a0, a1, b0, b1, c0, c1; const int ktb = C.ktb, kte = C.kte;
+    if (ktb < kte) IDX_KLOADC(a0, a1, ktb); if (ktb + 1 < kte) IDX_KLOADC(b0, b1, ktb + 1); if (ktb + 2 < kte) IDX_KLOADC(c0, c1, ktb + 2);
+    for (int kt = ktb; kt < kte; kt += 3) {
+        pass_tile<PASS>(C, a0, a1, Q, kt); if (kt + 3 < kte) IDX_KLOADC(a0, a1, kt + 3);
+        if (kt + 1 < kte) { pass_tile<PASS>(C, b0, b1, Q, kt + 1); if (kt + 4 < kte) IDX_KLOADC(b0, b1, kt + 4); }
+        if (kt + 2 < kte) { pass_tile<PASS>(C, c0, c1, Q, kt + 2); if (kt + 5 < kte) IDX_KLOADC(c0, c1, kt + 5); }
+    }
+}
+#undef IDX_KLOADC
 
 __device__ __forceinline__ void unit(int b, int qt, const bf16_t* __restrict__ O1, const bf16_t* __restrict__ KIDX, unsigned* __restrict__ MASK, LAS unsigned char* lds) {
     int tid_ = threadIdx.x; asm volatile("" : "+v"(tid_));
     const int tid = tid_, lane = tid & 63, r32 = lane & 31, hi = lane >> 5; const int wid = __builtin_amdgcn_readfirstlane(tid >> 6);
     const size_t rowbase = (size_t)b * S; const int nkt = 2 * ((qt >> 1) + 1);
+    const int kper = (nkt + 7) >> 3, ktb = wid * kper, kte = (ktb + kper < nkt) ? ktb + kper : nkt;
     LAS unsigned* hist = (LAS unsigned*)(lds + L_HIST); LAS unsigned* spfx = (LAS unsigned*)(lds + L_PFX); LAS int* sneed = (LAS int*)(lds + L_NEED);
-    bf16x8 qf[8][2]; float wv[8];
+    QOps Q;
     { const bf16_t* qrow = O1 + (rowbase + qt * 32 + r32) * LD1;
-#pragma unroll
-      for (int h = 0; h < 8; ++h) { qf[h][0] = *(const bf16x8*)(qrow + O_QIDX + 32 * h + hi * 8); qf[h][1] = *(const bf16x8*)(qrow + O_QIDX + 32 * h + 16 + hi * 8); }
       const u32x4 ww = *(const u32x4*)(qrow + O_WIDX);
-      const float sc = 0.35355339059327373f * 0.17677669529663687f;
-      wv[0] = bflo(ww.x) * sc; wv[1] = bfhi(ww.x) * sc; wv[2] = bflo(ww.y) * sc; wv[3] = bfhi(ww.y) * sc; wv[4] = bflo(ww.z) * sc; wv[5] = bfhi(ww.z) * sc; wv[6] = bflo(ww.w) * sc; wv[7] = bfhi(ww.w) * sc; }
+      Q.wv[0] = bflo(ww.x); Q.wv[1] = bfhi(ww.x); Q.wv[2] = bflo(ww.y); Q.wv[3] = bfhi(ww.y); Q.wv[4] = bflo(ww.z); Q.wv[5] = bfhi(ww.z); Q.wv[6] = bflo(ww.w); Q.wv[7] = bfhi(ww.w);
+      float qs[2][8];
+#pragma unroll
+      for (int s2 = 0; s2 < 2; ++s2)
+#pragma unroll
+          for (int j = 0; j < 8; ++j) qs[s2][j] = 0.f;
+#pragma unroll
+      for (int h = 0; h < 8; ++h)
+#pragma unroll
+          for (int s2 = 0; s2 < 2; ++s2) {
+              const u32x4 qv = *(const u32x4*)(qrow + O_QIDX + 32 * h + 16 * s2 + hi * 8);
+              Q.qf[h][s2] = __builtin_bit_cast(bf16x8, qv);
+              qs[s2][0] = __builtin_fmaf(Q.wv[h], bflo(qv.x), qs[s2][0]); qs[s2][1] = __builtin_fmaf(Q.wv[h], bfhi(qv.x), qs[s2][1]);
+              qs[s2][2] = __builtin_fmaf(Q.wv[h], bflo(qv.y), qs[s2][2]); qs[s2][3] = __builtin_fmaf(Q.wv[h], bfhi(qv.y), qs[s2][3]);
+              qs[s2][4] = __builtin_fmaf(Q.wv[h], bflo(qv.z), qs[s2][4]); qs[s2][5] = __builtin_fmaf(Q.wv[h], bfhi(qv.z), qs[s2][5]);
+              qs[s2][6] = __builtin_fmaf(Q.wv[h], bflo(qv.w), qs[s2][6]); qs[s2][7] = __builtin_fmaf(Q.wv[h], bfhi(qv.w), qs[s2][7]);
+          }
+#pragma unroll
+      for (int s2 = 0; s2 < 2; ++s2) {
+          u32x4 hv, lv; unsigned* hp = (unsigned*)&hv; unsigned* lp = (unsigned*)&lv;
+#pragma unroll
+          for (int j = 0; j < 4; ++j) {
+              const unsigned hw = pk2(qs[s2][2 * j], qs[s2][2 * j + 1]);
+              hp[j] = hw; lp[j] = pk2(qs[s2][2 * j] - bflo(hw), qs[s2][2 * j + 1] - bfhi(hw));
+          }
+          Q.qb[0][s2] = __builtin_bit_cast(bf16x8, hv); Q.qb[1][s2] = __builtin_bit_cast(bf16x8, lv);
+      } }
     const bf16_t* kbase = KIDX + rowbase * 32;
+    LAS unsigned* lcnt = (LAS unsigned*)(lds + L_LCNT); LAS unsigned* blist = (LAS unsigned*)(lds + L_LIST);
+    unsigned short* mbase = (unsigned short*)MASK + ((size_t)b * att::MASK_TILES_PER_BATCH + att::mask_tile_off(qt)) * 64;
     unsigned tau = 0u;
+    bool need_mask_pass = true;
     if (nkt * 32 > 256) {
-        if (tid < 32) { spfx[tid] = 0u; sneed[tid] = 256; }
-        for (int pass = 0; pass < 4; ++pass) {
+        if (tid < 32) { spfx[tid] = 0u; sneed[tid] = 256; lcnt[tid] = 0u; }
+        for (int pass = 0; pass < 3; ++pass) {
             for (int e = tid; e < 32 * HROW; e += 512) hist[e] = 0u;
             asm volatile("s_waitcnt lgkmcnt(0)\n\ts_barrier" ::: "memory");
-            const unsigned pfx = spfx[r32]; const int sh_bin = 24 - 8 * pass;
-            for (int kt = wid; kt < nkt; kt += 8) {
-                float acc[16]; score_tile(acc, kbase + (size_t)kt * 32 * 32, r32, hi, qf, wv);
-#pragma unroll
-                for (int r = 0; r < 16; ++r) {
-                    const unsigned key = f2key(acc[r]);
-                    const bool match = (pass == 0) || ((key >> (sh_bin + 8)) == pfx);
-                    if (match) __hip_atomic_fetch_add(hist + r32 * HROW + ((key >> sh_bin) & 255u), 1u, __ATOMIC_RELAXED, __HIP_MEMORY_SCOPE_WORKGROUP);
-                }
-            }
-            asm volatile("s_waitcnt lgkmcnt(0)\n\ts_barrier" ::: "memory");
+            { PassCtx C; C.kbase = kbase; C.hrow = hist + r32 * HROW; C.lcnt_q = lcnt + r32; C.blist_q = blist + r32 * LCAP; C.mbase = mbase; C.pfx = spfx[r32];
+              C.lane = lane; C.r32 = r32; C.hi = hi; C.ktb = ktb; C.kte = kte;
+              if (pass == 0) pass_loop<0>(C, Q); else if (pass == 1) pass_loop<1>(C, Q); else pass_loop<2>(C, Q); }
+            asm volatile("s_waitcnt vmcnt(0) lgkmcnt(0)\n\ts_barrier" ::: "memory");
+            const int nbits = (pass == 2) ? 10 : 11;
 #pragma unroll 1
             for (int qi = 0; qi < 4; ++qi) {
-                const int q = wid * 4 + qi; const LAS unsigned* hr = hist + q * HROW + 4 * lane;
-                const int c0 = (int)hr[0], c1 = (int)hr[1], c2 = (int)hr[2], c3 = (int)hr[3];
-                const int c = (c0 + c1) + (c2 + c3);
+                const int q = wid * 4 + qi; const LAS unsigned* hr = hist + q * HROW + 16 * lane;
+                unsigned wv_[16]; int c = 0;
+#pragma unroll
+                for (int i = 0; i < 16; ++i) { wv_[i] = hr[i]; c += (int)(wv_[i] & 0xffffu) + (int)(wv_[i] >> 16); }
                 int sfx = c;
 #pragma unroll
                 for (int d = 1; d < 64; d <<= 1) { const int o = __shfl_down(sfx, d); sfx += (lane + d < 64) ? o : 0; }
                 const int above = sfx - c, need = sneed[q];
                 if (sfx >= need && above < need) {
-                    int run = above, bstar, nn;
-                    if (run + c3 >= need) { bstar = 3; nn = need - run; }
-                    else { run += c3; if (run + c2 >= need) { bstar = 2; nn = need - run; }
-                    else { run += c2; if (run + c1 >= need) { bstar = 1; nn = need - run; }
-                    else { run += c1; bstar = 0; nn = need - run; } } }
-                    spfx[q] = (spfx[q] << 8) | (unsigned)(4 * lane + bstar); sneed[q] = nn;
+                    int run = above, bstar = 0, nn = need; bool done = false;
+#pragma unroll
+                    for (int i = 15; i >= 0; --i) {
+                        const int chi = (int)(wv_[i] >> 16), clo = (int)(wv_[i] & 0xffffu);
+                        if (!done) { if (run + chi >= need) { bstar = 2 * i + 1; nn = need - run; done = true; } else run += chi; }
+                        if (!done) { if (run + clo >= need) { bstar = 2 * i; nn = need - run; done = true; } else run += clo; }
+                    }
+                    spfx[q] = (spfx[q] << nbits) | (unsigned)(32 * lane + bstar); sneed[q] = nn;
                 }
             }
             asm volatile("s_waitcnt lgkmcnt(0)\n\ts_barrier" ::: "memory");
         }
         tau = spfx[r32];
-    }
-    unsigned short* mbase = (unsigned short*)MASK + ((size_t)b * att::MASK_TILES_PER_BATCH + att::mask_tile_off(qt)) * 64;
-    for (int kt = wid; kt < nkt; kt += 8) {
-        float acc[16]; score_tile(acc, kbase + (size_t)kt * 32 * 32, r32, hi, qf, wv);
-        unsigned bits = 0u;
-#pragma unroll
-        for (int r = 0; r < 16; ++r) bits |= (f2key(acc[r]) >= tau) ? (1u << r) : 0u;
-        mbase[(size_t)(kt >> 1) * 128 + lane * 2 + (kt & 1)] = (unsigned short)bits;
-    }
+        const bool overflow = __any(lcnt[r32] > (unsigned)LCAP) != 0;
+        if (!overflow) {
+            need_mask_pass = false;
+            const unsigned n = lcnt[r32], tq = tau & 1023u;
+            for (unsigned i = 0; i < n; ++i) {
+                const unsigned e = blist[r32 * LCAP + i]; const int ekt = (int)(e >> 20);
+                if (((e >> 14) & 63u) == (unsigned)lane && ekt >= ktb && ekt < kte && (e & 1023u) >= tq) {
+                    unsigned short* wp = mbase + (size_t)(ekt >> 1) * 128 + lane * 2 + (ekt & 1);
+                    *wp = (unsigned short)(*wp | (1u << ((e >> 10) & 15u)));
+                }
+            }
+        }
+    }
+#define IDX_MASK_BODY(K0, K1, KT) do { float acc[16]; score_tile(acc, K0, K1, Q); unsigned bits = 0u; \
+        _Pragma("unroll") for (int r = 0; r < 16; ++r) bits |= (f2key(acc[r]) >= tau) ? (1u << r) : 0u; \
+        mbase[(size_t)((KT) >> 1) * 128 + lane * 2 + ((KT) & 1)] = (unsigned short)bits; } while (0)
+    if (need_mask_pass)
+    { bf16x8 a0, a1, b0, b1, c0, c1;
+      if (ktb < kte) IDX_KLOAD(a0, a1, ktb); if (ktb + 1 < kte) IDX_KLOAD(b0, b1, ktb + 1); if (ktb + 2 < kte) IDX_KLOAD(c0, c1, ktb + 2);
+      for (int kt = ktb; kt < kte; kt += 3) {
+          IDX_MASK_BODY(a0, a1, kt); if (kt + 3 < kte) IDX_KLOAD(a0, a1, kt + 3);
+          if (kt + 1 < kte) { IDX_MASK_BODY(b0, b1, kt + 1); if (kt + 4 < kte) IDX_KLOAD(b0, b1, kt + 4); }
+          if (kt + 2 < kte) { IDX_MASK_BODY(c0, c1, kt + 2); if (kt + 5 < kte) IDX_KLOAD(c0, c1, kt + 5); }
+      } }
+#undef IDX_MASK_BODY
     asm volatile("s_waitcnt lgkmcnt(0)\n\ts_barrier" ::: "memory");
 }
+#undef IDX_KLOAD
 
 __device__ __forceinline__ void phase(const bf16_t* O1, const bf16_t* KIDX, unsigned* MASK, LAS unsigned char* lds, int G, int bid) {
     for (int p = bid; p < 512; p += G) {
@@ -743,23 +849,23 @@
     }
 }
 
-__device__ __forceinline__ void phase_mla(Frame& F) {
+__device__ __forceinline__ void phase_mla(Frame& F, bool dry = false) {
     unsigned char* ws = F.p.ws;
     att::Tensors X{};
     X.Q = (const bf16_t*)(ws + WS_Q); X.ldq = 768; X.hq = 96;
     X.K0 = (const bf16_t*)(ws + WS_H); X.ldk = 1024; X.hk = 128; X.K1 = (const bf16_t*)(ws + WS_KPE);
     X.V = (const bf16_t*)(ws + WS_H) + 64; X.ldv = 1024; X.hv = 128;
     X.O = (bf16_t*)(ws + WS_OUT1) + O_ZA; X.ldo = LD1; X.mask = nullptr; X.rel_bias = nullptr;
-    att::phase<false>(X, F.lds, F.G, F.bid);
-}
-__device__ __forceinline__ void phase_dsa(Frame& F) {
+    att::phase<false>(X, F.lds, F.G, F.bid, dry);
+}
+__device__ __forceinline__ void phase_dsa(Frame& F, bool dry = false) {
     unsigned char* ws = F.p.ws; bf16_t* O1 = (bf16_t*)(ws + WS_OUT1);
     att::Tensors X{};
     X.Q = O1 + O_QB; X.ldq = LD1; X.hq = 64;
     X.K0 = O1 + O_KB; X.ldk = LD1; X.hk = 64; X.K1 = nullptr;
     X.V = O1 + O_VB; X.ldv = LD1; X.hv = 64;
     X.O = O1 + O_ZB; X.ldo = LD1; X.mask = (const unsigned long long*)(ws + WS_MASK); X.rel_bias = F.p.rel_bias;
-    att::phase<true>(X, F.lds, F.G, F.bid);
+    att::phase<true>(X, F.lds, F.G, F.bid, dry);
 }
 
 __device__ __forceinline__ void phase_idx(Frame& F) {
@@ -767,212 +873,120 @@
     idx::phase((const bf16_t*)(ws + WS_OUT1), (const bf16_t*)(ws + WS_KIDX), (unsigned*)(ws + WS_MASK), F.lds, F.G, F.bid);
 }
 
-__global__ void __launch_bounds__(64) k_mla(Ptrs p) {
-    __shared__ float Ks[32][96];
-    __shared__ float Vs[32][64];
-    const bf16_t* Q = (const bf16_t*)(p.ws + WS_Q); const bf16_t* KV = (const bf16_t*)(p.ws + WS_H); const bf16_t* KPE = (const bf16_t*)(p.ws + WS_KPE);
-    bf16_t* O1 = (bf16_t*)(p.ws + WS_OUT1);
-    const int c = blockIdx.x, h = blockIdx.y, b = blockIdx.z, t = threadIdx.x;
-    const size_t m = (size_t)b * S + c * 64 + t;
-    float q[96], o[64];
-#pragma unroll
-    for (int d = 0; d < 96; ++d) q[d] = bf2f(Q[m * 768 + h * 96 + d]);
-#pragma unroll
-    for (int d = 0; d < 64; ++d) o[d] = 0.f;
-    float mx = -INFINITY, l = 0.f;
-    const int nkeys = (c + 1) * 64;
-    for (int k0 = 0; k0 < nkeys; k0 += 32) {
-        __syncthreads();
-        for (int e = t; e < 32 * 96; e += 64) {
-            const int j = e / 96, d = e % 96; const size_t n = (size_t)b * S + k0 + j;
-            Ks[j][d] = (d < 64) ? bf2f(KV[n * 1024 + h * 128 + d]) : bf2f(KPE[n * 32 + (d - 64)]);
+typedef unsigned long long u64_t;
+#define XB_TMO      128
+#define XB_XCNT(j)  (256  + 64 * (j))
+#define XB_XSUB(j)  (1280 + 64 * (j))
+#define XB_XGEN(j)  (2304 + 64 * (j))
+#define XB_TOP      3328
+#define XB_TOPGEN   3392
+#define XCD_BAR_WORDS 3456
+#define XB_SPIN_CAP (1u << 18)
+
+__device__ __forceinline__ unsigned xb_ld(unsigned* p)              { return __hip_atomic_load(p, __ATOMIC_RELAXED, __HIP_MEMORY_SCOPE_AGENT); }
+__device__ __forceinline__ unsigned xb_add(unsigned* p, unsigned v) { return __hip_atomic_fetch_add(p, v, __ATOMIC_RELAXED, __HIP_MEMORY_SCOPE_AGENT); }
+__device__ __forceinline__ unsigned xb_xcc_id() { return (unsigned)__builtin_amdgcn_s_getreg((3 << 11) | 20) & 0xFu; }
+#define XB_SPIN(cond, bar) do { unsigned _sp = 0; while (cond) { __builtin_amdgcn_s_sleep(1); \
+    if ((++_sp & 255u) == 0u) { if (xb_ld(&(bar)[XB_TMO])) break; if (_sp > XB_SPIN_CAP) { atomicAdd(&(bar)[XB_TMO], 1u); break; } } } } while (0)
+
+struct XcdBarrier {
+    unsigned* bar; unsigned x;
+    volatile LAS unsigned* st;
+};
+
+__device__ __forceinline__ XcdBarrier xcd_barrier_post(unsigned* bar, volatile LAS unsigned* st) {
+    XcdBarrier b; b.bar = bar; b.x = xb_xcc_id(); b.st = st;
+    if (threadIdx.x == 0) (void)xb_add(&bar[XB_XCNT(b.x)], 1u);
+    return b;
+}
+__device__ __forceinline__ void xcd_barrier_complete(unsigned* bar, unsigned x, unsigned& nloc, unsigned& nx) {
+    const unsigned G = gridDim.x * gridDim.y * gridDim.z;
+    unsigned sum, cnt, mine, sp = 0u;
+    for (;;) {
+        sum = 0u; cnt = 0u; mine = 0u;
+#pragma unroll
+        for (unsigned j = 0; j < 16; ++j) { const unsigned c = xb_ld(&bar[XB_XCNT(j)]); sum += c; cnt += (c > 0u) ? 1u : 0u; mine = (j == x) ? c : mine; }
+        if (sum == G) break;
+        __builtin_amdgcn_s_sleep(1);
+        if ((++sp & 255u) == 0u) { if (xb_ld(&bar[XB_TMO])) break; if (sp > XB_SPIN_CAP) { atomicAdd(&bar[XB_TMO], 1u); break; } }
+    }
+    nloc = mine > 0u ? mine : 1u; nx = cnt > 0u ? cnt : 1u;
+}
+
+__device__ __forceinline__ void xcd_barrier(const XcdBarrier& b) {
+    asm volatile("s_waitcnt vmcnt(0)" ::: "memory");
+    __syncthreads();
+    if (threadIdx.x == 0) {
+        unsigned* bar = b.bar;
+        __builtin_amdgcn_s_waitcnt(0);
+        unsigned nloc = b.st[0], nx = b.st[1];
+        if (nloc == 0u) { xcd_barrier_complete(bar, b.x, nloc, nx); b.st[0] = nloc; b.st[1] = nx; }
+        const unsigned old = xb_add(&bar[XB_XSUB(b.x)], 1u);
+        const unsigned gen = old / nloc;
+        if (old + 1u == (gen + 1u) * nloc) {
+            __builtin_amdgcn_fence(__ATOMIC_RELEASE, "agent");
+            asm volatile("s_waitcnt vmcnt(0)" ::: "memory");
+            const unsigned og = xb_add(&bar[XB_TOP], 1u);
+            const unsigned tg = og / nx;
+            if (og + 1u == (tg + 1u) * nx) xb_add(&bar[XB_TOPGEN], 1u);
+            else XB_SPIN(xb_ld(&bar[XB_TOPGEN]) == tg, bar);
+            __builtin_amdgcn_fence(__ATOMIC_ACQUIRE, "agent");
+            xb_add(&bar[XB_XGEN(b.x)], 1u);
+            asm volatile("s_waitcnt vmcnt(0)" ::: "memory");
+        } else {
+            XB_SPIN(xb_ld(&bar[XB_XGEN(b.x)]) == gen, bar);
+            __builtin_amdgcn_fence(__ATOMIC_ACQUIRE, "agent");
+            asm volatile("s_waitcnt vmcnt(0)" ::: "memory");
         }
-        for (int e = t; e < 32 * 64; e += 64) { const int j = e >> 6, d = e & 63; const size_t n = (size_t)b * S + k0 + j; Vs[j][d] = bf2f(KV[n * 1024 + h * 128 + 64 + d]); }
-        __syncthreads();
-        for (int j = 0; j < 32; ++j) {
-            float s = 0.f;
-#pragma unroll
-            for (int d = 0; d < 96; ++d) s = fmaf(q[d], Ks[j][d], s);
-            const float mn = fmaxf(mx, s), al = exp2f(mx - mn), pp = exp2f(s - mn);
-            l = l * al + pp; mx = mn;
-#pragma unroll
-            for (int d = 0; d < 64; ++d) o[d] = fmaf(pp, Vs[j][d], o[d] * al);
-        }
-    }
-    const float li = 1.f / l;
-#pragma unroll
-    for (int d = 0; d < 64; ++d) { bf16_t* zp = O1 + m * LD1 + O_ZA + h * 64 + d; *zp = f2bf(o[d] * li * bf2f(*zp)); }
-}
-
-__device__ __forceinline__ unsigned f2key(float f) { const unsigned u = __float_as_uint(f); return (u & 0x80000000u) ? ~u : (u | 0x80000000u); }
-__device__ __forceinline__ int t5_bucket(int rel) {
-    const int n = rel < 0 ? -rel : rel; const int r = rel > 0 ? 16 : 0;
-    int v;
-    if (n < 8) v = n;
-    else { v = 8 + (int)(logf((float)n / 8.f) / 2.772588722239781f * 8.f); if (v > 15) v = 15; }
-    return r + v;
-}
-__global__ void __launch_bounds__(256) k_dsa(Ptrs p) {
-    __shared__ float sc[8192];
-    __shared__ float lg[8][256];
-    __shared__ float qi[8][32];
-    __shared__ float qb[512];
-    __shared__ float wv[8];
-    __shared__ float linv[8];
-    __shared__ int sel[256];
-    __shared__ int red[8];
-    __shared__ int cnt_s;
-    bf16_t* O1 = (bf16_t*)(p.ws + WS_OUT1); const bf16_t* KIDX = (const bf16_t*)(p.ws + WS_KIDX);
-    const int tid = threadIdx.x, lane = tid & 63, wid = tid >> 6;
-    const int m = blockIdx.x, b = m >> 13, qpos = m & (S - 1);
-    const size_t mb = (size_t)b * S;
-    const bf16_t* prow = O1 + (size_t)m * LD1;
-    qi[tid >> 5][tid & 31] = bf2f(prow[O_QIDX + tid]);
-    qb[tid] = bf2f(prow[O_QB + tid]); qb[tid + 256] = bf2f(prow[O_QB + tid + 256]);
-    if (tid < 8) wv[tid] = bf2f(prow[O_WIDX + tid]) * 0.35355339059327373f;
-    if (tid == 0) cnt_s = 0;
+    }
     __syncthreads();
-    const int nkeys = ((qpos >> 6) + 1) * 64;
-    for (int k = tid; k < nkeys; k += 256) {
-        const bf16_t* kp = KIDX + (mb + k) * 32;
-        float kf[32];
-#pragma unroll
-        for (int d = 0; d < 32; ++d) kf[d] = bf2f(kp[d]);
-        float score = 0.f;
-#pragma unroll 1
-        for (int h = 0; h < 8; ++h) {
-            float s = 0.f;
-#pragma unroll
-            for (int d = 0; d < 32; ++d) s = fmaf(qi[h][d], kf[d], s);
-            s *= 0.17677669529663687f;
-            score += fmaxf(s, 0.f) * wv[h];
-        }
-        sc[k] = score;
-    }
+}
+
+constexpr int CW_BAR = 4096;
+constexpr size_t CTL_ZERO_BYTES = 65536;
+constexpr int LDS_MISC = 135680;
+struct Args { Ptrs p; int ph_lo, ph_hi; };
+__global__ void __launch_bounds__(512, 2) mega_fwd(Args a) {
+    extern __shared__ __attribute__((aligned(16))) unsigned char lds_raw[];
+    Frame F; F.lds = (LAS unsigned char*)lds_raw; F.tid = threadIdx.x; F.lane = F.tid & 63; F.wave = __builtin_amdgcn_readfirstlane(F.tid >> 6);
+    F.G = gridDim.x; F.bid = blockIdx.x; F.p = a.p;
+    cooperative_groups::grid_group grid = cooperative_groups::this_grid();
+    volatile LAS unsigned* st = (volatile LAS unsigned*)(F.lds + LDS_MISC);
+    if (F.tid < 4) st[F.tid] = 0u;
     __syncthreads();
-    int nsel;
-    if (nkeys <= 256) {
-        nsel = nkeys;
-        if (tid < nkeys) sel[tid] = tid;
-    } else {
-        unsigned th = 0u;
-        for (int bit = 31; bit >= 0; --bit) {
-            const unsigned tt = th | (1u << bit);
-            int c = 0;
-            for (int k = tid; k < nkeys; k += 256) c += (f2key(sc[k]) >= tt) ? 1 : 0;
-#pragma unroll
-            for (int o = 1; o < 64; o <<= 1) c += __shfl_xor(c, o);
-            if (lane == 0) red[wid] = c;
-            __syncthreads();
-            const int tot = red[0] + red[1] + red[2] + red[3];
-            __syncthreads();
-            if (tot >= 256) th = tt;
-        }
-        int cg = 0, ce = 0;
-        for (int k = tid; k < nkeys; k += 256) { const unsigned kk = f2key(sc[k]); cg += (kk > th) ? 1 : 0; ce += (kk == th) ? 1 : 0; }
-#pragma unroll
-        for (int o = 1; o < 64; o <<= 1) { cg += __shfl_xor(cg, o); ce += __shfl_xor(ce, o); }
-        if (lane == 0) { red[wid] = cg; red[4 + wid] = ce; }
-        __syncthreads();
-        const int totg = red[0] + red[1] + red[2] + red[3], tote = red[4] + red[5] + red[6] + red[7];
-        const int need = 256 - totg;
-        for (int k = tid; k < nkeys; k += 256) {
-            const unsigned kk = f2key(sc[k]);
-            if (kk > th || (kk == th && tote == need)) { const int pp = atomicAdd(&cnt_s, 1); sel[pp] = k; }
-        }
-        __syncthreads();
-        if (tote != need && tid == 0) {
-            int pp = cnt_s, left = need;
-            for (int k = 0; k < nkeys && left > 0; ++k) if (f2key(sc[k]) == th) { sel[pp++] = k; --left; }
-        }
-        nsel = 256;
-    }
-    __syncthreads();
-    if (tid < nsel) {
-        const int key = sel[tid];
-        const bf16_t* kp = O1 + (mb + key) * LD1 + O_KB;
-        const int bk = t5_bucket(key - qpos);
-#pragma unroll 1
-        for (int h = 0; h < 8; ++h) {
-            float s = 0.f;
-#pragma unroll 1
-            for (int d8 = 0; d8 < 8; ++d8) {
-                const uint4 kv = *(const uint4*)(kp + h * 64 + d8 * 8);
-                const unsigned w[4] = {kv.x, kv.y, kv.z, kv.w};
-#pragma unroll
-                for (int e = 0; e < 4; ++e) {
-                    s = fmaf(qb[h * 64 + d8 * 8 + 2 * e], bflo(w[e]), s);
-                    s = fmaf(qb[h * 64 + d8 * 8 + 2 * e + 1], bfhi(w[e]), s);
-                }
-            }
-            lg[h][tid] = s + p.rel_bias[bk * 8 + h] * LOG2E;
-        }
-    }
-    __syncthreads();
-    {
-        const int h = tid >> 5, i = tid & 31;
-        float mxv = -INFINITY;
-        for (int j = i; j < nsel; j += 32) mxv = fmaxf(mxv, lg[h][j]);
-#pragma unroll
-        for (int o = 1; o < 32; o <<= 1) mxv = fmaxf(mxv, __shfl_xor(mxv, o));
-        float sm = 0.f;
-        for (int j = i; j < nsel; j += 32) { const float pp = exp2f(lg[h][j] - mxv); lg[h][j] = pp; sm += pp; }
-#pragma unroll
-        for (int o = 1; o < 32; o <<= 1) sm += __shfl_xor(sm, o);
-        if (i == 0) linv[h] = 1.f / sm;
-    }
-    __syncthreads();
-    {
-        const int h = tid >> 5, d2 = (tid & 31) * 2;
-        float a0 = 0.f, a1 = 0.f;
-        for (int j = 0; j < nsel; ++j) {
-            const float pp = lg[h][j];
-            const unsigned vv = *(const unsigned*)(O1 + (mb + sel[j]) * LD1 + O_VB + h * 64 + d2);
-            a0 = fmaf(pp, bflo(vv), a0); a1 = fmaf(pp, bfhi(vv), a1);
-        }
-        bf16_t* zp = O1 + (size_t)m * LD1 + O_ZB + h * 64 + d2;
-        zp[0] = f2bf(a0 * linv[h] * bf2f(zp[0]));
-        zp[1] = f2bf(a1 * linv[h] * bf2f(zp[1]));
-    }
-}
-
-#define PHASE_KERNEL(name, body) \
-__global__ void __launch_bounds__(512, 2) name(Ptrs p) { \
-    extern __shared__ __attribute__((aligned(16))) unsigned char lds_raw[]; \
-    Frame F; F.lds = (LAS unsigned char*)lds_raw; F.tid = threadIdx.x; F.lane = F.tid & 63; F.wave = __builtin_amdgcn_readfirstlane(F.tid >> 6); \
-    F.G = gridDim.x; F.bid = blockIdx.x; F.p = p; body(F); }
-PHASE_KERNEL(k_p0, phase0)
-PHASE_KERNEL(k_p1, phase1)
-PHASE_KERNEL(k_p1b, phase1b)
-PHASE_KERNEL(k_p4ab, phase4ab)
-PHASE_KERNEL(k_p4c, phase4c)
-PHASE_KERNEL(k_p5, phase5)
-PHASE_KERNEL(k_mla2, phase_mla)
-PHASE_KERNEL(k_idx, phase_idx)
-PHASE_KERNEL(k_dsa2, phase_dsa)
+    const XcdBarrier bar = xcd_barrier_post((unsigned*)(a.p.ws + WS_CTL) + CW_BAR, st);
+    const int lo = a.ph_lo, hi = a.ph_hi;
+#define RUN(k, body, CG) do { if (lo <= (k) && (k) < hi) { body; if ((k) + 1 < hi) { if (CG) grid.sync(); else xcd_barrier(bar); } } } while (0)
+    const bool dryrun = (a.ph_hi > 0);
+    RUN(0, { phase0(F); if (PROBE_DUP == 0) phase0(F); }, true);
+    RUN(1, { phase1(F); if (PROBE_DUP == 1) phase1(F); }, false);
+    RUN(2, { phase1b(F); if (PROBE_DUP == 2) phase1b(F); }, false);
+    RUN(3, { phase_mla(F); if (PROBE_DUP == 3) phase_mla(F, dryrun); phase_idx(F); if (PROBE_DUP == 8) phase_idx(F); }, false);
+    RUN(4, { phase_dsa(F); if (PROBE_DUP == 4) phase_dsa(F, dryrun); }, false);
+    RUN(5, { phase4ab(F); if (PROBE_DUP == 5) phase4ab(F); }, false);
+    RUN(6, { phase4c(F); if (PROBE_DUP == 6) phase4c(F); }, false);
+    RUN(7, phase5(F), false);
+#undef RUN
+}
 
 extern "C" void kernel_launch(void* const* d_in, const int* in_sizes, int n_in, void* d_out, int out_size, void* d_ws, size_t ws_size, hipStream_t stream) {
     static int grid = 0;
     if (grid == 0) {
         if (ws_size < WS_END) { fprintf(stderr, "kernel_launch: workspace too small: %zu < %zu\n", ws_size, (size_t)WS_END); grid = -1; return; }
-        int dev = 0, cus = 0;
+        int dev = 0, cus = 0, per_cu = 0;
         if (hipGetDevice(&dev) != hipSuccess || hipDeviceGetAttribute(&cus, hipDeviceAttributeMultiprocessorCount, dev) != hipSuccess) { grid = -1; return; }
-        const void* ks[9] = {(const void*)k_p0, (const void*)k_p1, (const void*)k_p1b, (const void*)k_p4ab, (const void*)k_p4c, (const void*)k_p5, (const void*)k_mla2, (const void*)k_idx, (const void*)k_dsa2};
-        for (int i = 0; i < 9; ++i) if (hipFuncSetAttribute(ks[i], hipFuncAttributeMaxDynamicSharedMemorySize, LDS_BYTES) != hipSuccess) { fprintf(stderr, "hipFuncSetAttribute failed\n"); grid = -1; return; }
+        if (hipFuncSetAttribute((const void*)mega_fwd, hipFuncAttributeMaxDynamicSharedMemorySize, LDS_BYTES) != hipSuccess) { fprintf(stderr, "kernel_launch: hipFuncSetAttribute failed\n"); grid = -1; return; }
+        if (hipOccupancyMaxActiveBlocksPerMultiprocessor(&per_cu, (const void*)mega_fwd, 512, LDS_BYTES) != hipSuccess || per_cu < 1) { fprintf(stderr, "kernel_launch: occupancy query failed (%d)\n", per_cu); (void)hipGetLastError(); grid = -1; return; }
         grid = cus;
     }
     if (grid < 0) return;
-    Ptrs p{};
-    p.x = (const float*)d_in[0]; p.norm_g = (const float*)d_in[1]; p.w_in = (const float*)d_in[2]; p.g_q = (const float*)d_in[3]; p.w_uq = (const float*)d_in[4];
-    p.g_kv = (const float*)d_in[5]; p.w_ukv = (const float*)d_in[6]; p.w_oa = (const float*)d_in[7]; p.w_ob = (const float*)d_in[8]; p.w_out = (const float*)d_in[9];
-    p.rel_bias = (const float*)d_in[10]; p.final_g = (const float*)d_in[11]; p.out = (float*)d_out; p.ws = (unsigned char*)d_ws;
-    hipLaunchKernelGGL(k_p0, dim3(grid), dim3(512), LDS_BYTES, stream, p);
-    hipLaunchKernelGGL(k_p1, dim3(grid), dim3(512), LDS_BYTES, stream, p);
-    hipLaunchKernelGGL(k_p1b, dim3(grid), dim3(512), LDS_BYTES, stream, p);
-    hipLaunchKernelGGL(k_mla2, dim3(grid), dim3(512), LDS_BYTES, stream, p);
-    hipLaunchKernelGGL(k_idx, dim3(grid), dim3(512), LDS_BYTES, stream, p);
-    hipLaunchKernelGGL(k_dsa2, dim3(grid), dim3(512), LDS_BYTES, stream, p);
-    hipLaunchKernelGGL(k_p4ab, dim3(grid), dim3(512), LDS_BYTES, stream, p);
-    hipLaunchKernelGGL(k_p4c, dim3(grid), dim3(512), LDS_BYTES, stream, p);
-    hipLaunchKernelGGL(k_p5, dim3(grid), dim3(512), LDS_BYTES, stream, p);
-}
+    if (hipMemsetAsync((char*)d_ws + WS_CTL, 0, CTL_ZERO_BYTES, stream) != hipSuccess) { fprintf(stderr, "kernel_launch: hipMemsetAsync failed\n"); return; }
+    Args a{};
+    a.p.x = (const float*)d_in[0]; a.p.norm_g = (const float*)d_in[1]; a.p.w_in = (const float*)d_in[2]; a.p.g_q = (const float*)d_in[3]; a.p.w_uq = (const float*)d_in[4];
+    a.p.g_kv = (const float*)d_in[5]; a.p.w_ukv = (const float*)d_in[6]; a.p.w_oa = (const float*)d_in[7]; a.p.w_ob = (const float*)d_in[8]; a.p.w_out = (const float*)d_in[9];
+    a.p.rel_bias = (const float*)d_in[10]; a.p.final_g = (const float*)d_in[11]; a.p.out = (float*)d_out; a.p.ws = (unsigned char*)d_ws;
+    a.ph_lo = 0; a.ph_hi = 8;
+    void* args[] = {&a};
+    const hipError_t e = hipLaunchCooperativeKernel((const void*)mega_fwd, dim3(grid), dim3(512), args, LDS_BYTES, stream);
+    if (e != hipSuccess) fprintf(stderr, "kernel_launch: cooperative launch failed: %s (grid %d)\n", hipGetErrorString(e), grid);
+}
```

After: 2.355 ms. 1.12x faster.
